# Optimization experiments

Measured on AMD Instinct MI355X. Metric: run time of the kernel, lower is better.

Reference implementation:

```python
"""Hybrid bidirectional encoder trunk (DEPTH layers) applied to two request batches with shared weights.

Inputs : x_prompt (BATCH, SEQ, D_MODEL), x_sample (DEC_BATCH, DEC_SEQ, D_MODEL), per-layer weights stacked on a leading DEPTH axis.
Outputs: (y_prompt (BATCH, SEQ, D_MODEL), y_sample (DEC_BATCH, DEC_SEQ, D_MODEL)).

Each layer (DeepNorm post-norm):
  x <- LN1(alpha*x + W_out [DiffAttn_ALiBi(x) ; BiMLSTM(x)])   (parallel head groups, one combined input projection)
  x <- LN2(alpha*x + ConvGatedFFN(x))
"""
import math
import jax, jax.numpy as jnp
from jax import lax

D_MODEL = 1024
BATCH = 16
SEQ = 4096
DEPTH = 2
DEC_BATCH = 32
DEC_SEQ = 2048

ATT_HEADS = 4
ATT_QK_DIM = 64
ATT_V_DIM = 128
ATT_WIDTH = ATT_HEADS * ATT_V_DIM
LSTM_HEADS = 4
LSTM_QK_DIM = 64
LSTM_V_DIM = 128
LSTM_WIDTH = LSTM_HEADS * LSTM_V_DIM
MIX_WIDTH = ATT_WIDTH + LSTM_WIDTH
N_GATES = 4 * LSTM_HEADS
COL_WIDTHS = (ATT_HEADS * 2 * ATT_QK_DIM,
              ATT_HEADS * 2 * ATT_QK_DIM,
              ATT_WIDTH,
              LSTM_HEADS * LSTM_QK_DIM,
              LSTM_HEADS * LSTM_QK_DIM,
              LSTM_WIDTH,
              LSTM_WIDTH,
              N_GATES)
IN_WIDTH = 512 + 512 + 512 + 256 + 256 + 512 + 512 + 16
V_COLS = ((1024, 1536), (2048, 2560))
D_FF = 2816
CONV_WIDTH = 3
Q_BLOCK = 128
CHUNK = 128
ALPHA = (2 * DEPTH) ** 0.25
BETA = (8 * DEPTH) ** -0.25
EPS = 1e-5


def _split_cols(proj):
    out, start = [], 0
    for w in COL_WIDTHS:
        out.append(proj[..., start:start + w])
        start += w
    return out


def _layer_norm(x, g, b):
    xf = x.astype(jnp.float32)
    mu = jnp.mean(xf, -1, keepdims=True)
    var = jnp.mean(jnp.square(xf - mu), -1, keepdims=True)
    y = (xf - mu) * lax.rsqrt(var + EPS) * g.astype(jnp.float32) + b.astype(jnp.float32)
    return y.astype(x.dtype)


def _head_rmsnorm(h, gain):
    B, S, H, dv = h.shape
    hf = h.astype(jnp.float32)
    hf = hf * lax.rsqrt(jnp.mean(hf * hf, -1, keepdims=True) + EPS)
    return hf.reshape(B, S, H * dv) * gain.astype(jnp.float32)


def _alibi_slopes(n):
    return jnp.power(2.0, -8.0 * jnp.arange(1, n + 1, dtype=jnp.float32) / n)


def _diff_attention(q, k, v, lam):
    B, S, H, _, dk = q.shape
    dv = v.shape[-1]
    nb = S // Q_BLOCK
    qb = (q * (dk ** -0.5)).reshape(B, nb, Q_BLOCK, H, 2, dk).transpose(1, 0, 2, 3, 4, 5)
    pos_k = jnp.arange(S, dtype=jnp.float32)
    slopes = _alibi_slopes(H)

    def block(args):
        qi, start = args
        pos_q = start + jnp.arange(Q_BLOCK, dtype=jnp.float32)
        bias = -slopes[:, None, None] * jnp.abs(pos_q[:, None] - pos_k[None, :])
        s = jnp.einsum('bqhcd,bshcd->bhcqs', qi, k, preferred_element_type=jnp.float32)
        p = jax.nn.softmax(s + bias[None, :, None], axis=-1)
        a = p[:, :, 0] - lam * p[:, :, 1]
        return jnp.einsum('bhqs,bshd->bqhd', a.astype(v.dtype), v)

    starts = jnp.arange(nb, dtype=jnp.float32) * Q_BLOCK
    out = lax.map(block, (qb, starts))
    return out.transpose(1, 0, 2, 3, 4).reshape(B, S, H, dv)


def _mlstm_direction(q, k, v, ig, lf):
    """Chunkwise stabilised mLSTM, one direction (increasing position).
    q,k: (B,H,S,dk) (k pre-scaled); v: (B,H,S,dv); ig: log input gate (B,H,S); lf: log forget gate (B,H,S).
    Returns h_tilde = C_t q_t / max(|n_t . q_t|, 1): (B,H,S,dv) float32."""
    B, H, S, dk = q.shape
    dv = v.shape[-1]
    L = CHUNK
    nc = S // L
    qc = q.reshape(B, H, nc, L, dk)
    kc = k.reshape(B, H, nc, L, dk)
    vc = v.reshape(B, H, nc, L, dv)
    igc = ig.reshape(B, H, nc, L)
    b = jnp.cumsum(lf.reshape(B, H, nc, L), axis=-1)
    g = b[..., -1]
    tri = jnp.tril(jnp.ones((L, L), dtype=bool))
    D = jnp.where(tri, b[..., :, None] - b[..., None, :] + igc[..., None, :], -jnp.inf)
    w_end = g[..., None] - b + igc
    m_loc = jnp.max(w_end, -1)
    e_end = jnp.exp(w_end - m_loc[..., None])
    ke = kc.astype(jnp.float32) * e_end[..., None]
    C_loc = jnp.einsum('bhcld,bhcle->bhcde', ke, vc.astype(jnp.float32))
    n_loc = jnp.sum(ke, axis=3)

    def step(carry, inp):
        C, n, m = carry
        Cl, nl, ml, gc = inp
        m_new = jnp.maximum(gc + m, ml)
        a = jnp.exp(gc + m - m_new)
        bb = jnp.exp(ml - m_new)
        C_new = a[..., None, None] * C + bb[..., None, None] * Cl
        n_new = a[..., None] * n + bb[..., None] * nl
        return (C_new, n_new, m_new), (C, n, m)

    init = (jnp.zeros((B, H, dk, dv), jnp.float32), jnp.zeros((B, H, dk), jnp.float32),
            jnp.zeros((B, H), jnp.float32))
    xs = (jnp.moveaxis(C_loc, 2, 0), jnp.moveaxis(n_loc, 2, 0),
          jnp.moveaxis(m_loc, 2, 0), jnp.moveaxis(g, 2, 0))
    _, (C_prev, n_prev, m_prev) = lax.scan(step, init, xs)
    C_prev = jnp.moveaxis(C_prev, 0, 2)
    n_prev = jnp.moveaxis(n_prev, 0, 2)
    m_prev = jnp.moveaxis(m_prev, 0, 2)

    inter_log = b + m_prev[..., None]
    m_out = jnp.maximum(inter_log, jnp.max(D, -1))
    e_inter = jnp.exp(inter_log - m_out)
    P = jnp.exp(D - m_out[..., None])
    qf = qc.astype(jnp.float32)
    sqk = jnp.einsum('bhcjd,bhcsd->bhcjs', qf, kc.astype(jnp.float32)) * P
    num = (e_inter[..., None] * jnp.einsum('bhcjd,bhcde->bhcje', qf, C_prev)
           + jnp.einsum('bhcjs,bhcse->bhcje', sqk, vc.astype(jnp.float32)))
    den = e_inter * jnp.einsum('bhcjd,bhcd->bhcj', qf, n_prev) + jnp.sum(sqk, -1)
    h = num / jnp.maximum(jnp.abs(den), jnp.exp(-m_out))[..., None]
    return h.reshape(B, H, S, dv)


def _mixer(x, w_in, gate_bias, lam_q1, lam_k1, lam_q2, lam_k2, att_g, lstm_g, w_out, lam_init):
    B, S, _ = x.shape
    aq, ak, av, lq, lk, lv, lo, lg = _split_cols(x @ w_in)
    lam = (jnp.exp(jnp.sum(lam_q1.astype(jnp.float32) * lam_k1.astype(jnp.float32)))
           - jnp.exp(jnp.sum(lam_q2.astype(jnp.float32) * lam_k2.astype(jnp.float32))) + lam_init)
    att = _diff_attention(aq.reshape(B, S, ATT_HEADS, 2, ATT_QK_DIM),
                          ak.reshape(B, S, ATT_HEADS, 2, ATT_QK_DIM),
                          av.reshape(B, S, ATT_HEADS, ATT_V_DIM), lam)
    att = _head_rmsnorm(att, att_g) * (1.0 - lam_init)
    q = lq.reshape(B, S, LSTM_HEADS, LSTM_QK_DIM).transpose(0, 2, 1, 3)
    k = (lk.reshape(B, S, LSTM_HEADS, LSTM_QK_DIM) * (LSTM_QK_DIM ** -0.5)).transpose(0, 2, 1, 3)
    v = lv.reshape(B, S, LSTM_HEADS, LSTM_V_DIM).transpose(0, 2, 1, 3)
    gates = (lg.astype(jnp.float32) + gate_bias.astype(jnp.float32)).reshape(B, S, 4, LSTM_HEADS)
    gates = gates.transpose(2, 0, 3, 1)
    ig_f, lf_f = gates[0], jax.nn.log_sigmoid(gates[1])
    ig_b, lf_b = gates[2], jax.nn.log_sigmoid(gates[3])
    h_f = _mlstm_direction(q, k, v, ig_f, lf_f)
    fl = lambda t: jnp.flip(t, axis=2)
    h_b = fl(_mlstm_direction(fl(q), fl(k), fl(v), fl(ig_b), fl(lf_b)))
    h = (h_f + h_b).transpose(0, 2, 1, 3)
    lstm = jax.nn.sigmoid(lo.astype(jnp.float32)) * _head_rmsnorm(h, lstm_g)
    mixed = jnp.concatenate([att, lstm], axis=-1).astype(x.dtype)
    return mixed @ w_out


def _conv_ffn(x, w_gu, conv_w, conv_b, w_down):
    S = x.shape[1]
    gu = x @ w_gu
    gate, up = gu[..., :D_FF], gu[..., D_FF:]
    half = CONV_WIDTH // 2
    gp = jnp.pad(gate, ((0, 0), (half, half), (0, 0)))
    conv = conv_b.astype(gate.dtype) + sum(gp[:, j:j + S] * conv_w[j] for j in range(CONV_WIDTH))
    hmid = jax.nn.gelu(conv.astype(jnp.float32), approximate=False) * up.astype(jnp.float32)
    return hmid.astype(x.dtype) @ w_down


def _trunk(x, w_in, gate_bias, lam_q1, lam_k1, lam_q2, lam_k2, att_norm_g, lstm_norm_g, w_out,
           ln1_g, ln1_b, w_gu, conv_w, conv_b, w_down, ln2_g, ln2_b):
    for l in range(DEPTH):
        lam_init = 0.8 - 0.6 * math.exp(-0.3 * l)
        mix = _mixer(x, w_in[l], gate_bias[l], lam_q1[l], lam_k1[l], lam_q2[l], lam_k2[l],
                     att_norm_g[l], lstm_norm_g[l], w_out[l], lam_init)
        x = _layer_norm(ALPHA * x + mix.astype(x.dtype), ln1_g[l], ln1_b[l])
        ffn = _conv_ffn(x, w_gu[l], conv_w[l], conv_b[l], w_down[l])
        x = _layer_norm(ALPHA * x + ffn.astype(x.dtype), ln2_g[l], ln2_b[l])
    return x


def setup_inputs(seed: int = 0) -> dict:
    key = jax.random.key(seed)
    ks = jax.random.split(key, 20)
    f32 = jnp.float32
    nrm = lambda k, shape: jax.random.normal(k, shape, f32)
    col = jnp.arange(IN_WIDTH)
    v_mask = ((col >= V_COLS[0][0]) & (col < V_COLS[0][1])) | ((col >= V_COLS[1][0]) & (col < V_COLS[1][1]))
    col_scale = jnp.where(v_mask, BETA, 1.0).astype(f32)
    w_in = nrm(ks[2], (DEPTH, D_MODEL, IN_WIDTH)) * (D_MODEL ** -0.5) * col_scale
    f_off = jnp.linspace(3.0, 6.0, LSTM_HEADS, dtype=f32)
    zero_h = jnp.zeros((LSTM_HEADS,), f32)
    gate_off = jnp.concatenate([zero_h, f_off, zero_h, f_off])
    gate_bias = gate_off + 0.1 * nrm(ks[3], (DEPTH, N_GATES))
    return {
        "x_prompt": nrm(ks[0], (BATCH, SEQ, D_MODEL)),
        "x_sample": nrm(ks[1], (DEC_BATCH, DEC_SEQ, D_MODEL)),
        "w_in": w_in,
        "gate_bias": gate_bias,
        "lam_q1": 0.1 * nrm(ks[4], (DEPTH, ATT_QK_DIM)),
        "lam_k1": 0.1 * nrm(ks[5], (DEPTH, ATT_QK_DIM)),
        "lam_q2": 0.1 * nrm(ks[6], (DEPTH, ATT_QK_DIM)),
        "lam_k2": 0.1 * nrm(ks[7], (DEPTH, ATT_QK_DIM)),
        "att_norm_g": 1.0 + 0.02 * nrm(ks[8], (DEPTH, ATT_WIDTH)),
        "lstm_norm_g": 1.0 + 0.02 * nrm(ks[9], (DEPTH, LSTM_WIDTH)),
        "w_out": nrm(ks[10], (DEPTH, MIX_WIDTH, D_MODEL)) * (MIX_WIDTH ** -0.5) * BETA,
        "ln1_g": 1.0 + 0.02 * nrm(ks[11], (DEPTH, D_MODEL)),
        "ln1_b": 0.02 * nrm(ks[12], (DEPTH, D_MODEL)),
        "w_gu": nrm(ks[13], (DEPTH, D_MODEL, 2 * D_FF)) * (D_MODEL ** -0.5) * BETA,
        "conv_w": nrm(ks[14], (DEPTH, CONV_WIDTH, D_FF)) * (CONV_WIDTH ** -0.5),
        "conv_b": 0.02 * nrm(ks[15], (DEPTH, D_FF)),
        "w_down": nrm(ks[16], (DEPTH, D_FF, D_MODEL)) * (D_FF ** -0.5) * BETA,
        "ln2_g": 1.0 + 0.02 * nrm(ks[17], (DEPTH, D_MODEL)),
        "ln2_b": 0.02 * nrm(ks[18], (DEPTH, D_MODEL)),
    }


def reference(x_prompt, x_sample, w_in, gate_bias, lam_q1, lam_k1, lam_q2, lam_k2, att_norm_g,
              lstm_norm_g, w_out, ln1_g, ln1_b, w_gu, conv_w, conv_b, w_down, ln2_g, ln2_b):
    y_prompt = _trunk(x_prompt, w_in, gate_bias, lam_q1, lam_k1, lam_q2, lam_k2, att_norm_g, lstm_norm_g,
                      w_out, ln1_g, ln1_b, w_gu, conv_w, conv_b, w_down, ln2_g, ln2_b)
    y_sample = _trunk(x_sample, w_in, gate_bias, lam_q1, lam_k1, lam_q2, lam_k2, att_norm_g, lstm_norm_g,
                      w_out, ln1_g, ln1_b, w_gu, conv_w, conv_b, w_down, ln2_g, ln2_b)
    return (y_prompt, y_sample)
```

## Files before the change

### kernel.hip

```cpp
#include <hip/hip_runtime.h>
#include <hip/hip_cooperative_groups.h>
#include <cstdio>
#include <cstdint>
namespace cg = cooperative_groups;

#ifndef PHMASK
#define PHMASK 0xffff
#endif
#ifndef MK_MULTI
#define MK_MULTI 0
#endif

#define LAS __attribute__((address_space(3)))
typedef unsigned short bf16_t;
typedef short bf16x8 __attribute__((ext_vector_type(8)));
typedef short s16x4 __attribute__((ext_vector_type(4)));
typedef float f32x2 __attribute__((ext_vector_type(2)));
typedef float f32x4 __attribute__((ext_vector_type(4)));
typedef float f32x8 __attribute__((ext_vector_type(8)));
typedef float f32x16 __attribute__((ext_vector_type(16)));
typedef unsigned u32x2 __attribute__((ext_vector_type(2)));
typedef unsigned u32x4 __attribute__((ext_vector_type(4)));

constexpr int DM = 1024, NPROJ = 3072, NPROJ_PAD = 3328, NIN = 3088, DFF = 2816, NGU = 5632;
constexpr int MT = 65536;
constexpr float ALPHA = 1.4142135623730951f, EPS = 1e-5f;
constexpr int LDS_BYTES = 147456;
constexpr int EPI_LDS = 131072;

constexpr size_t MiB = 1u << 20;
constexpr size_t WS_CTL = 0, CTL_BYTES = 1 * MiB;
constexpr size_t CTL_KMAX = 32768;
constexpr size_t CTL_C1IN = 65536, CTL_C2IN = 81920, CTL_C1GU = 98304, CTL_C2GU = 147456;
constexpr size_t WS_LAM = 1 * MiB;
constexpr size_t WS_WIN = 2 * MiB, WS_WOUT = 15 * MiB, WS_WGU = 19 * MiB, WS_WDN = 41 * MiB;
constexpr size_t WS_ST1 = 52 * MiB, WS_ST2 = 54 * MiB, WS_GATES = 56 * MiB, WS_EDGE = 60 * MiB;
constexpr size_t WS_XB = 80 * MiB, WS_MIXED = 208 * MiB, WS_PROJ = 336 * MiB, WS_END = 720 * MiB;

__device__ __forceinline__ unsigned cvt_pk_bf16(float lo, float hi) { unsigned r; asm volatile("v_cvt_pk_bf16_f32 %0, %1, %2" : "=v"(r) : "v"(lo), "v"(hi)); return r; }
__device__ __forceinline__ float bf2f(bf16_t b) { return __uint_as_float(((unsigned)b) << 16); }
__device__ __forceinline__ bf16_t f2bf(float f) { return (bf16_t)(cvt_pk_bf16(f, 0.f) & 0xffffu); }
__device__ __forceinline__ float gelu_erf(float v) {
    const float av = fabsf(v), t = __builtin_amdgcn_rcpf(av * 0.2316418882f + 1.0f);
    float q = t * 0.5307027145f + (-0.7265760135f); q = q * t + 0.7107068705f; q = q * t + (-0.142248368f); q = q * t + 0.127414796f; q = q * t;
    const float e = __builtin_amdgcn_exp2f((v * v) * (-0.72134752044f));
    const float m = v * (q * e);
    return v < 0.f ? m : v - m;
}
__device__ __forceinline__ int crow(int r, int hi) { return (r & 3) + 8 * (r >> 2) + 4 * hi; }
#define EPI_BAR() do { asm volatile("s_waitcnt lgkmcnt(0)" ::: "memory"); __builtin_amdgcn_s_barrier(); asm volatile("" ::: "memory"); } while (0)
#define SBAR() __builtin_amdgcn_sched_barrier(0)
__device__ __forceinline__ int opaque_tid() { int t = threadIdx.x; asm volatile("" : "+v"(t)); return t; }

namespace pg8 {
constexpr int BM = 256, BK = 64, HALF = 128, HTB = HALF * BK * 2, STAGE_BYTES = 8 * HTB, NXCD = 8, WGM = 8;
__host__ __device__ __forceinline__ int lds_byte(int r, int c) { const int st = (r >> 4) * 2 + (c >> 5), rr = r & 15, cc = c & 31, ob = rr * 64 + cc * 2; return st * 1024 + (ob ^ (((ob >> 9) & 1) << 5)); }
__host__ __device__ __forceinline__ void stage_rc(int b, int& R, int& C) { const int st = b / 1024, sb = b % 1024, swz = sb ^ (((sb >> 9) & 1) << 5); R = (st >> 1) * 16 + swz / 64; C = (st & 1) * 32 + (swz % 64) / 2; }
__host__ __device__ __forceinline__ int perm32(int rho) { const int n = rho >> 4, i = rho & 15; return 8 * (i >> 2) + 4 * n + (i & 3); }
struct Unit { int pm, pn; };
struct Gemm { const bf16_t* A; const bf16_t* Bt; int M, N, K; };
struct StaticOrder {
    int nM, nN, nwg, G, c;
    __host__ __device__ void init(int M, int N, int G_, int c_) { nM = M / BM; nN = N / BM; nwg = nM * nN; G = G_; c = c_; }
    __host__ __device__ bool next(int i, Unit& u) const {
        const long L = (long)i * G + c; if (L >= nwg) return false;
        int wgid = (int)L; { const int q = nwg / NXCD, r = nwg % NXCD, xcd = wgid % NXCD, off = wgid / NXCD; wgid = (xcd < r ? xcd * (q + 1) : r * (q + 1) + (xcd - r) * q) + off; }
        const int nig = WGM * nN, gid = wgid / nig, fm = gid * WGM, gsz = (nM - fm) < WGM ? (nM - fm) : WGM;
        u.pm = fm + ((wgid % nig) % gsz); u.pn = (wgid % nig) / gsz; return true;
    }
    __device__ __forceinline__ void a_ready(const Unit&) const {}
    __device__ __forceinline__ void done(const Unit&) const {}
};

template <class Epi, class Sched>
__device__ __forceinline__ void gemm_phase(LAS unsigned char* lds, const Gemm g, const Sched& S, const Epi& E) {
    const int tid = opaque_tid(), wid = __builtin_amdgcn_readfirstlane(tid >> 6), lane = tid & 63, wr = wid >> 2, wc = wid & 3, fr = lane & 15, fq = lane >> 4;
    const int K = g.K, nt = K / BK;
    unsigned voffA[2], voffB[2];
#pragma unroll
    for (int i = 0; i < 2; ++i) { int R, C; stage_rc(tid * 16 + i * 8192, R, C); const int Rb = Epi::PERM ? ((R & ~31) + perm32(R & 31)) : R;
        voffA[i] = (unsigned)(R * K + C) * 2u; voffB[i] = (unsigned)(Rb * K + C) * 2u; }
    const size_t kstep = (size_t)(BK * 2);
    const size_t hstep = (size_t)HALF * K * 2;
    const size_t tstep = 2 * hstep;
    const unsigned ldsw = (unsigned)wid * 1024u;
    const int aoff = lds_byte(wr * 64 + fr, fq * 8), boff = lds_byte(wc * 32 + fr, fq * 8);
#define PG8_SA(b, h) (((b) * 2 + (h)) * HTB)
#define PG8_SB(b, h) ((4 + (b) * 2 + (h)) * HTB)
#define PG8_STAGE(bufoff, gbase, voff) do { _Pragma("unroll") for (int _i = 0; _i < 2; ++_i) \
        __builtin_amdgcn_global_load_lds((const unsigned*)((const char*)(gbase) + (voff)[_i]), (LAS unsigned*)(lds + (bufoff) + ldsw + _i * 8192), 16, 0, 0); } while (0)
#define PG8_LDA(dst, b, h) do { _Pragma("unroll") for (int m = 0; m < 4; ++m) _Pragma("unroll") for (int k = 0; k < 2; ++k) dst[m][k] = *(const LAS bf16x8*)(lds + PG8_SA(b, h) + aoff + m * 2048 + k * 1024); } while (0)
#define PG8_LDB(dst, b, h) do { _Pragma("unroll") for (int n = 0; n < 2; ++n) _Pragma("unroll") for (int k = 0; k < 2; ++k) dst[n][k] = *(const LAS bf16x8*)(lds + PG8_SB(b, h) + boff + n * 2048 + k * 1024); } while (0)
#define PG8_MMA(ai, bj, At, Bt) do { __builtin_amdgcn_s_setprio(1); _Pragma("unroll") for (int m = 0; m < 4; ++m) _Pragma("unroll") for (int n = 0; n < 2; ++n) _Pragma("unroll") for (int k = 0; k < 2; ++k) \
        acc[ai][bj][m][n] = __builtin_amdgcn_mfma_f32_16x16x32_bf16(Bt[n][k], At[m][k], acc[ai][bj][m][n], 0, 0, 0); __builtin_amdgcn_s_setprio(0); } while (0)
#define PG8_WAIT_V(n) asm volatile("s_waitcnt vmcnt(" #n ")" ::: "memory")
#define PG8_WAIT_L(n) asm volatile("s_waitcnt lgkmcnt(" #n ")" ::: "memory")
#define PG8_BAR __builtin_amdgcn_s_barrier()
#define PG8_SCHED __builtin_amdgcn_sched_barrier(0)
    Unit cur, nxt; int ui = 0;
    if (!S.next(0, cur)) return;
    f32x4 acc[2][2][4][2];
#pragma unroll
    for (int a = 0; a < 2; ++a)
#pragma unroll
        for (int b = 0; b < 2; ++b)
#pragma unroll
            for (int m = 0; m < 4; ++m)
#pragma unroll
                for (int n = 0; n < 2; ++n) acc[a][b][m][n] = (f32x4){0.f, 0.f, 0.f, 0.f};
    bf16x8 At[4][2], B0[2][2], B1[2][2];
    const char* cA = (const char*)g.A + (size_t)cur.pm * tstep; const char* cB = (const char*)g.Bt + (size_t)cur.pn * tstep;
    PG8_STAGE(PG8_SB(0, 0), cB, voffB); PG8_STAGE(PG8_SB(0, 1), cB + hstep, voffB); PG8_STAGE(PG8_SA(0, 0), cA, voffA); PG8_STAGE(PG8_SA(0, 1), cA + hstep, voffA);
    if (wr == 1) PG8_BAR;
    PG8_WAIT_V(2); PG8_BAR;
    PG8_STAGE(PG8_SB(1, 0), cB + kstep, voffB); PG8_STAGE(PG8_SA(1, 0), cA + kstep, voffA); PG8_STAGE(PG8_SB(1, 1), cB + hstep + kstep, voffB);
    PG8_WAIT_V(6); PG8_BAR;
    for (;;) {
        const bool has_next = S.next(ui + 1, nxt);
        const char* nA = has_next ? (const char*)g.A + (size_t)nxt.pm * tstep : cA; const char* nB = has_next ? (const char*)g.Bt + (size_t)nxt.pn * tstep : cB;
        for (int t = 0; t < nt; t += 2) {
            const bool last = (t == nt - 2);
            const char* a1 = cA + (size_t)(t + 1) * kstep;
            const char* a2 = last ? nA : cA + (size_t)(t + 2) * kstep; const char* b2 = last ? nB : cB + (size_t)(t + 2) * kstep;
            const char* a3 = a2 + kstep; const char* b3 = b2 + kstep;
            PG8_LDB(B0, 0, 0); PG8_LDB(B1, 0, 1); PG8_SCHED; PG8_LDA(At, 0, 0); PG8_STAGE(PG8_SA(1, 1), a1 + hstep, voffA);
            PG8_WAIT_V(8); PG8_WAIT_L(0); PG8_BAR; PG8_MMA(0, 0, At, B0); PG8_MMA(0, 1, At, B1); PG8_BAR; PG8_SCHED;
            PG8_LDA(At, 0, 1); PG8_STAGE(PG8_SB(0, 0), b2, voffB); PG8_STAGE(PG8_SB(0, 1), b2 + hstep, voffB); PG8_STAGE(PG8_SA(0, 0), a2, voffA);
            PG8_WAIT_V(8); PG8_WAIT_L(0); PG8_BAR; PG8_MMA(1, 0, At, B0); PG8_MMA(1, 1, At, B1); PG8_BAR; PG8_SCHED;
            PG8_LDB(B0, 1, 0); PG8_LDB(B1, 1, 1); PG8_SCHED; PG8_LDA(At, 1, 0); PG8_STAGE(PG8_SA(0, 1), a2 + hstep, voffA);
            PG8_WAIT_V(8); PG8_WAIT_L(0); PG8_BAR; PG8_MMA(0, 0, At, B0); PG8_MMA(0, 1, At, B1); PG8_BAR; PG8_SCHED;
            PG8_LDA(At, 1, 1); PG8_STAGE(PG8_SB(1, 0), b3, voffB); PG8_STAGE(PG8_SB(1, 1), b3 + hstep, voffB); PG8_STAGE(PG8_SA(1, 0), a3, voffA);
            PG8_WAIT_V(8); PG8_WAIT_L(0); PG8_BAR; PG8_MMA(1, 0, At, B0); PG8_MMA(1, 1, At, B1); PG8_BAR; PG8_SCHED;
        }
        if (wr == 0) PG8_BAR;
        E(acc, cur, wr, wc, fr, fq);
        if (!has_next) break;
#pragma unroll
        for (int a = 0; a < 2; ++a)
#pragma unroll
            for (int b = 0; b < 2; ++b)
#pragma unroll
                for (int m = 0; m < 4; ++m)
#pragma unroll
                    for (int n = 0; n < 2; ++n) acc[a][b][m][n] = (f32x4){0.f, 0.f, 0.f, 0.f};
        cur = nxt; cA = nA; cB = nB; ++ui;
        if (wr == 1) PG8_BAR;
    }
    PG8_WAIT_V(0);
    PG8_BAR;
#undef PG8_SA
#undef PG8_SB
#undef PG8_STAGE
#undef PG8_LDA
#undef PG8_LDB
#undef PG8_MMA
#undef PG8_WAIT_V
#undef PG8_WAIT_L
#undef PG8_BAR
#undef PG8_SCHED
}
}

__device__ __forceinline__ void row_stats(const f32x2* st, int row, float& mu, float& rstd) {
    const f32x4 a = *(const f32x4*)(st + (size_t)row * 4), b = *(const f32x4*)(st + (size_t)row * 4 + 2);
    const float s = (a[0] + a[2]) + (b[0] + b[2]), q = (a[1] + a[3]) + (b[1] + b[3]);
    mu = s * (1.f / 1024.f); const float var = fmaxf(q * (1.f / 1024.f) - mu * mu, 0.f); rstd = rsqrtf(var + EPS);
}

__device__ __forceinline__ void tile_stats_to_lds(const f32x2* st, int row0, LAS f32x2* S, int tid) {
    if (tid < 256) { float mu, rstd; row_stats(st, row0 + tid, mu, rstd); S[tid] = (f32x2){mu, rstd}; }
    EPI_BAR();
}
struct EpiProj {
    static constexpr bool PERM = true;
    bf16_t* O; float* gates; const float* gate_bias; const f32x2* stats; const float* c1; const float* c2; LAS f32x2* S;
    __device__ __forceinline__ void operator()(f32x4 (&acc)[2][2][4][2], const pg8::Unit& u, int wr, int wc, int fr, int fq) const {
        asm volatile("" : "+v"(fr), "+v"(fq));
        const int colt = u.pn * 256 + wc * 32 + 8 * fq;
        if (stats) tile_stats_to_lds(stats, u.pm * 256, S, (wr * 4 + wc) * 64 + fq * 16 + fr);
        f32x4 c1v[2][2], c2v[2][2];
#pragma unroll
        for (int bj = 0; bj < 2; ++bj)
#pragma unroll
            for (int n = 0; n < 2; ++n) {
                if (stats) { c1v[bj][n] = *(const f32x4*)(c1 + colt + bj * 128 + 4 * n); c2v[bj][n] = *(const f32x4*)(c2 + colt + bj * 128 + 4 * n); }
                else { c1v[bj][n] = (f32x4){0.f, 0.f, 0.f, 0.f}; c2v[bj][n] = (f32x4){0.f, 0.f, 0.f, 0.f}; } }
        const float sc = (u.pn < 2 || u.pn == 7) ? 0.125f : 1.0f;
#pragma unroll
        for (int ai = 0; ai < 2; ++ai)
#pragma unroll
            for (int m = 0; m < 4; ++m) {
                const int row = u.pm * 256 + ai * 128 + wr * 64 + m * 16 + fr;
                float mu = 0.f, rstd = 1.f; if (stats) { const f32x2 sr = S[ai * 128 + wr * 64 + m * 16 + fr]; mu = sr.x; rstd = sr.y; }
                if (u.pn < 12) {
#pragma unroll
                    for (int bj = 0; bj < 2; ++bj) {
                        const f32x4 v0 = ((acc[ai][bj][m][0] - mu * c1v[bj][0]) * rstd + c2v[bj][0]) * sc, v1 = ((acc[ai][bj][m][1] - mu * c1v[bj][1]) * rstd + c2v[bj][1]) * sc;
                        u32x4 w; w.x = cvt_pk_bf16(v0[0], v0[1]); w.y = cvt_pk_bf16(v0[2], v0[3]); w.z = cvt_pk_bf16(v1[0], v1[1]); w.w = cvt_pk_bf16(v1[2], v1[3]);
                        *(u32x4*)(O + (size_t)row * NPROJ + colt + bj * 128) = w; }
                } else if (wc == 0 && fq < 2) {
#pragma unroll
                    for (int n = 0; n < 2; ++n) {
                        const f32x4 gb = *(const f32x4*)(gate_bias + 8 * fq + 4 * n);
                        *(f32x4*)(gates + (size_t)row * 16 + 8 * fq + 4 * n) = (acc[ai][0][m][n] - mu * c1v[0][n]) * rstd + c2v[0][n] + gb; }
                }
            }
    }
};

struct EpiRes {
    static constexpr bool PERM = false;
    const float* xin; float* v; const f32x2* st_in; const float* g_in; const float* b_in; f32x2* st_out; bf16_t* xb; LAS f32x2* P; LAS f32x2* S;
    __device__ __forceinline__ void operator()(f32x4 (&acc)[2][2][4][2], const pg8::Unit& u, int wr, int wc, int fr, int fq) const {
        asm volatile("" : "+v"(fr), "+v"(fq));
        const int colb = u.pn * 256 + wc * 32 + 4 * fq;
        if (!xin) tile_stats_to_lds(st_in, u.pm * 256, S, (wr * 4 + wc) * 64 + fq * 16 + fr);
        f32x4 gv[2][2], bv[2][2];
#pragma unroll
        for (int bj = 0; bj < 2; ++bj)
#pragma unroll
            for (int n = 0; n < 2; ++n) {
                if (!xin) { gv[bj][n] = *(const f32x4*)(g_in + colb + bj * 128 + n * 16); bv[bj][n] = *(const f32x4*)(b_in + colb + bj * 128 + n * 16); }
                else { gv[bj][n] = (f32x4){1.f, 1.f, 1.f, 1.f}; bv[bj][n] = (f32x4){0.f, 0.f, 0.f, 0.f}; } }
#pragma unroll
        for (int ai = 0; ai < 2; ++ai)
#pragma unroll
            for (int m = 0; m < 4; ++m) {
                const int rl = ai * 128 + wr * 64 + m * 16 + fr; const int row = u.pm * 256 + rl;
                float mu = 0.f, rstd = 1.f; if (!xin) { const f32x2 sr = S[rl]; mu = sr.x; rstd = sr.y; }
                const float* src = xin ? xin : v;
                float s = 0.f, q = 0.f;
#pragma unroll
                for (int bj = 0; bj < 2; ++bj)
#pragma unroll
                    for (int n = 0; n < 2; ++n) {
                        const size_t off = (size_t)row * DM + colb + bj * 128 + n * 16;
                        const f32x4 xv = *(const f32x4*)(src + off);
                        const f32x4 xp = (xv - mu) * rstd * gv[bj][n] + bv[bj][n];
                        const f32x4 o = xp * ALPHA + acc[ai][bj][m][n];
                        *(f32x4*)(v + off) = o;
                        if (xb) { u32x2 w; w.x = cvt_pk_bf16(o[0], o[1]); w.y = cvt_pk_bf16(o[2], o[3]); *(u32x2*)(xb + off) = w; }
                        s += (o[0] + o[1]) + (o[2] + o[3]); q += (o[0] * o[0] + o[1] * o[1]) + (o[2] * o[2] + o[3] * o[3]);
                    }
                s += __shfl_xor(s, 16); s += __shfl_xor(s, 32); q += __shfl_xor(q, 16); q += __shfl_xor(q, 32);
                if (fq == 0) P[rl * 4 + wc] = (f32x2){s, q};
            }
        EPI_BAR();
        const int tid = (wr * 4 + wc) * 64 + fq * 16 + fr;
        if (tid < 256) {
            const f32x2 a = P[tid * 4 + 0], b = P[tid * 4 + 1], c = P[tid * 4 + 2], d = P[tid * 4 + 3];
            st_out[(size_t)(u.pm * 256 + tid) * 4 + u.pn] = (f32x2){(a.x + b.x) + (c.x + d.x), (a.y + b.y) + (c.y + d.y)};
        }
    }
};

struct EpiGU {
    static constexpr bool PERM = false;
    bf16_t* hmid; float* edge; const f32x2* stats; const float* c1; const float* c2; const float* cw; const float* cb; LAS float* halo; LAS f32x2* S;
    __device__ __forceinline__ void operator()(f32x4 (&acc)[2][2][4][2], const pg8::Unit& u, int wr, int wc, int fr, int fq) const {
        asm volatile("" : "+v"(fr), "+v"(fq));
        const int colb = wc * 32 + 4 * fq; const int lane = fq * 16 + fr;
        const int jch0 = u.pn * 128 + colb;
        tile_stats_to_lds(stats, u.pm * 256, S, (wr * 4 + wc) * 64 + lane);
        u32x2 gk[2][4][2], uk[2][4][2];
        {
            f32x4 c1v[2][2], c2v[2][2];
#pragma unroll
            for (int bj = 0; bj < 2; ++bj)
#pragma unroll
                for (int n = 0; n < 2; ++n) { c1v[bj][n] = *(const f32x4*)(c1 + u.pn * 256 + bj * 128 + colb + 16 * n); c2v[bj][n] = *(const f32x4*)(c2 + u.pn * 256 + bj * 128 + colb + 16 * n); }
#pragma unroll
            for (int ai = 0; ai < 2; ++ai)
#pragma unroll
                for (int m = 0; m < 4; ++m) {
                    const f32x2 sr = S[ai * 128 + wr * 64 + m * 16 + fr]; const float mu = sr.x, rstd = sr.y;
                    const int blk = ai * 2 + wr;
#pragma unroll
                    for (int n = 0; n < 2; ++n) {
                        const f32x4 gv = (acc[ai][0][m][n] - mu * c1v[0][n]) * rstd + c2v[0][n];
                        const f32x4 uv = (acc[ai][1][m][n] - mu * c1v[1][n]) * rstd + c2v[1][n];
                        gk[ai][m][n].x = cvt_pk_bf16(gv[0], gv[1]); gk[ai][m][n].y = cvt_pk_bf16(gv[2], gv[3]);
                        uk[ai][m][n].x = cvt_pk_bf16(uv[0], uv[1]); uk[ai][m][n].y = cvt_pk_bf16(uv[2], uv[3]);
                        if (m == 0) {
                            if (fr == 0) *(LAS u32x2*)(halo + (blk * 2 + 0) * 128 + (colb + 16 * n) / 2) = gk[ai][m][n];
                            if (ai == 0 && wr == 0 && fr <= 1) *(f32x4*)(edge + ((size_t)u.pm * 6 + fr) * DFF + jch0 + 16 * n) = gv;
                            if (ai == 0 && wr == 0 && fr == 0) *(f32x4*)(edge + ((size_t)u.pm * 6 + 4) * DFF + jch0 + 16 * n) = uv;
                        }
                        if (m == 3) {
                            if (fr == 15) *(LAS u32x2*)(halo + (blk * 2 + 1) * 128 + (colb + 16 * n) / 2) = gk[ai][m][n];
                            if (ai == 1 && wr == 1 && fr >= 14) *(f32x4*)(edge + ((size_t)u.pm * 6 + 2 + (fr - 14)) * DFF + jch0 + 16 * n) = gv;
                            if (ai == 1 && wr == 1 && fr == 15) *(f32x4*)(edge + ((size_t)u.pm * 6 + 5) * DFF + jch0 + 16 * n) = uv;
                        }
                    }
                    SBAR();
                }
        }
        EPI_BAR(); SBAR();
#define BLO(x) __uint_as_float((x) << 16)
#define BHI(x) __uint_as_float((x) & 0xffff0000u)
#pragma unroll
        for (int n = 0; n < 2; ++n) {
            const f32x4 w0 = *(const f32x4*)(cw + jch0 + 16 * n), w1 = *(const f32x4*)(cw + DFF + jch0 + 16 * n), w2 = *(const f32x4*)(cw + 2 * DFF + jch0 + 16 * n), cbv = *(const f32x4*)(cb + jch0 + 16 * n);
#pragma unroll
            for (int ai = 0; ai < 2; ++ai) {
                const int blk = ai * 2 + wr;
                u32x2 top = (u32x2){0u, 0u}, bot = (u32x2){0u, 0u};
                if (blk > 0) top = *(const LAS u32x2*)(halo + ((blk - 1) * 2 + 1) * 128 + (colb + 16 * n) / 2);
                if (blk < 3) bot = *(const LAS u32x2*)(halo + ((blk + 1) * 2 + 0) * 128 + (colb + 16 * n) / 2);
                u32x2 hk[4];
#pragma unroll
                for (int w = 0; w < 2; ++w) {
                    unsigned a_[4], b_[4], c_[4], d_[4];
#pragma unroll
                    for (int m = 0; m < 4; ++m) { const unsigned gv = gk[ai][m][n][w];
                        a_[m] = (unsigned)__shfl((int)gv, (lane - 1) & 63); b_[m] = (unsigned)__shfl((int)gv, (lane + 15) & 63);
                        c_[m] = (unsigned)__shfl((int)gv, (lane + 1) & 63); d_[m] = (unsigned)__shfl((int)gv, (lane - 15) & 63); }
#pragma unroll
                    for (int m = 0; m < 4; ++m) {
                        const unsigned prev = (fr > 0) ? a_[m] : (m > 0 ? b_[m > 0 ? m - 1 : 0] : top[w]);
                        const unsigned next = (fr < 15) ? c_[m] : (m < 3 ? d_[m < 3 ? m + 1 : 3] : bot[w]);
                        const unsigned cur = gk[ai][m][n][w], upw = uk[ai][m][n][w];
                        const float cv0 = cbv[2 * w] + w0[2 * w] * BLO(prev) + w1[2 * w] * BLO(cur) + w2[2 * w] * BLO(next);
                        const float cv1 = cbv[2 * w + 1] + w0[2 * w + 1] * BHI(prev) + w1[2 * w + 1] * BHI(cur) + w2[2 * w + 1] * BHI(next);
                        hk[m][w] = cvt_pk_bf16(gelu_erf(cv0) * BLO(upw), gelu_erf(cv1) * BHI(upw));
                    }
                    SBAR();
                }
#pragma unroll
                for (int m = 0; m < 4; ++m) {
                    const int rl = ai * 128 + wr * 64 + m * 16 + fr;
                    if (rl != 0 && rl != 255) *(u32x2*)(hmid + (size_t)(u.pm * 256 + rl) * DFF + jch0 + 16 * n) = hk[m];
                }
                SBAR();
            }
        }
#undef BLO
#undef BHI
    }
};

namespace att {
constexpr int KVBLK = 64, SHM_V = 16384, SHM_K = 16384, WS_OFF = 73728, OB_PITCH = 132;
constexpr float THR = 8.f;
#define KSWZ(row, colB) ((row) * 256 + ((colB) ^ (((row) & 7) << 4)))
__device__ __forceinline__ void alibi(f32x16& p0, f32x16& p1, float t0, float nslope) {
#pragma unroll
    for (int r = 0; r < 16; ++r) { const float kr = (float)((r & 3) + 8 * (r >> 2));
        p0[r] = fmaf(nslope, fabsf(t0 - kr), p0[r]); p1[r] = fmaf(nslope, fabsf(t0 - kr - 32.f), p1[r]); }
}
__device__ __forceinline__ void partialSM(f32x16& p0, f32x16& p1, float& m_reg, float& mn, float& alpha) {
    constexpr float C = 1.4426950408889634f;
    float pmax = p0[0];
#pragma unroll
    for (int r = 1; r < 16; ++r) pmax = fmaxf(pmax, p0[r]);
#pragma unroll
    for (int r = 0; r < 16; ++r) pmax = fmaxf(pmax, p1[r]);
    { auto rr = __builtin_amdgcn_permlane32_swap(__float_as_uint(pmax), __float_as_uint(pmax), false, false);
      pmax = fmaxf(__uint_as_float(rr[0]), __uint_as_float(rr[1])); }
    if (__builtin_expect(__all(pmax - m_reg <= THR), 1)) { mn = m_reg; alpha = 1.f; }
    else { mn = fmaxf(m_reg, pmax); alpha = __builtin_amdgcn_exp2f((m_reg - mn) * C); m_reg = mn; }
    const float mnC = -mn * C;
#pragma unroll
    for (int r = 0; r < 16; ++r) p0[r] = fmaf(p0[r], C, mnC);
#pragma unroll
    for (int r = 0; r < 16; ++r) p1[r] = fmaf(p1[r], C, mnC);
#pragma unroll
    for (int r = 0; r < 16; ++r) p0[r] = __builtin_amdgcn_exp2f(p0[r]);
}
__device__ __forceinline__ void finishSM(f32x16& p0, f32x16& p1, float alpha, float& l_reg, bf16x8& pa0, bf16x8& pa1, bf16x8& pa2, bf16x8& pa3) {
#pragma unroll
    for (int r = 0; r < 16; ++r) p1[r] = __builtin_amdgcn_exp2f(p1[r]);
    float ps = 0;
#pragma unroll
    for (int r = 0; r < 16; ++r) ps += p0[r];
#pragma unroll
    for (int r = 0; r < 16; ++r) ps += p1[r];
    { auto rr = __builtin_amdgcn_permlane32_swap(__float_as_uint(ps), __float_as_uint(ps), false, false);
      ps = __uint_as_float(rr[0]) + __uint_as_float(rr[1]); }
    l_reg = l_reg * alpha + ps;
#define PK4(P, BASE, OUT) do { unsigned a0 = cvt_pk_bf16(P[BASE + 0], P[BASE + 1]), a1 = cvt_pk_bf16(P[BASE + 2], P[BASE + 3]);   \
    unsigned b0 = cvt_pk_bf16(P[BASE + 4], P[BASE + 5]), b1 = cvt_pk_bf16(P[BASE + 6], P[BASE + 7]);                              \
    auto r0 = __builtin_amdgcn_permlane32_swap(a0, b0, false, false); auto r1 = __builtin_amdgcn_permlane32_swap(a1, b1, false, false); \
    u32x4 w = {r0[0], r1[0], r0[1], r1[1]}; OUT = *reinterpret_cast<bf16x8*>(&w); } while (0)
    PK4(p0, 0, pa0); PK4(p0, 8, pa1); PK4(p1, 0, pa2); PK4(p1, 8, pa3);
#undef PK4
}
__device__ __forceinline__ void qkt(f32x16& p0, f32x16& p1, const LAS char* Ks, const bf16x8* qr, int r32, int hi, int c) {
    p0 = f32x16{}; p1 = f32x16{};
#pragma unroll
    for (int d0 = 0; d0 < 4; ++d0) { const int cb = ((c * 4 + d0) * 16 + hi * 8) * 2;
        const bf16x8 b0 = *reinterpret_cast<const LAS bf16x8*>(Ks + KSWZ(r32, cb));
        const bf16x8 b1 = *reinterpret_cast<const LAS bf16x8*>(Ks + KSWZ(32 + r32, cb));
        p0 = __builtin_amdgcn_mfma_f32_32x32x16_bf16(b0, qr[d0], p0, 0, 0, 0);
        p1 = __builtin_amdgcn_mfma_f32_32x32x16_bf16(b1, qr[d0], p1, 0, 0, 0); }
}
__device__ __forceinline__ int v_st(int k, int c) { const int kk = (k & ~0xC) | ((k & 4) << 1) | ((k & 8) >> 1); return ((kk >> 3) * 4 + (c >> 5)) * 512 + ((kk & 7) * 32 + (c & 31)) * 2; }
__device__ __forceinline__ int v_rd_base(int lane) { return ((lane & 3) << 3) | (((lane >> 2) & 3) << 6) | (((lane >> 4) & 1) << 5) | (((lane >> 5) & 1) << 8); }
constexpr int v_rd_off(int d0, int ks, int half) { return d0 * 512 + ks * 4096 + half * 2048; }
template <int OFF> __device__ __forceinline__ s16x4 tr_read(int vb) {
    s16x4 r; asm volatile("ds_read_b64_tr_b16 %0, %1 offset:%2" : "=&v"(r) : "v"(vb), "i"(OFF) : "memory"); return r;
}
template <int D0> __device__ __forceinline__ void pv_one(f32x16& od, int vb, bf16x8 pa0, bf16x8 pa1, bf16x8 pa2, bf16x8 pa3) {
    const s16x4 l0 = tr_read<v_rd_off(D0, 0, 0)>(vb), h0 = tr_read<v_rd_off(D0, 0, 1)>(vb), l1 = tr_read<v_rd_off(D0, 1, 0)>(vb), h1 = tr_read<v_rd_off(D0, 1, 1)>(vb);
    const s16x4 l2 = tr_read<v_rd_off(D0, 2, 0)>(vb), h2 = tr_read<v_rd_off(D0, 2, 1)>(vb), l3 = tr_read<v_rd_off(D0, 3, 0)>(vb), h3 = tr_read<v_rd_off(D0, 3, 1)>(vb);
    asm volatile("s_waitcnt lgkmcnt(0)" ::: "memory"); SBAR();
#define PK(L, H) (bf16x8){L[0], L[1], L[2], L[3], H[0], H[1], H[2], H[3]}
    od = __builtin_amdgcn_mfma_f32_32x32x16_bf16(pa0, PK(l0, h0), od, 0, 0, 0);
    od = __builtin_amdgcn_mfma_f32_32x32x16_bf16(pa1, PK(l1, h1), od, 0, 0, 0);
    od = __builtin_amdgcn_mfma_f32_32x32x16_bf16(pa2, PK(l2, h2), od, 0, 0, 0);
    od = __builtin_amdgcn_mfma_f32_32x32x16_bf16(pa3, PK(l3, h3), od, 0, 0, 0);
#undef PK
}
__device__ __forceinline__ void pv_d0(f32x16* o, int vb, bf16x8 pa0, bf16x8 pa1, bf16x8 pa2, bf16x8 pa3) {
    pv_one<0>(o[0], vb, pa0, pa1, pa2, pa3); pv_one<1>(o[1], vb, pa0, pa1, pa2, pa3); pv_one<2>(o[2], vb, pa0, pa1, pa2, pa3); pv_one<3>(o[3], vb, pa0, pa1, pa2, pa3);
}

__device__ __forceinline__ void attn_unit(const bf16_t* __restrict__ proj, bf16_t* __restrict__ mixed, const float* __restrict__ att_g,
                                          int seq, long row0, int h, int qb, float lam, float nslope, float oscale, float kmax2, LAS char* lds) {
    const int tid = opaque_tid(), wid = tid >> 6, lane = tid & 63, r32 = lane & 31, hi = lane >> 5, c = wid >> 2, wq = wid & 3;
    LAS char* V_lds = lds; LAS char* K_lds = lds + 2 * SHM_V;
    LAS float* ws = (LAS float*)(lds + WS_OFF) + wid * 64; LAS float* li_l = ws; LAS float* al_l = ws + 32;
    float m_reg = -1e30f, l_reg = 0; f32x16 o[4] = {}; bf16x8 qr[4];
    const int qrow = qb * 128 + wq * 32 + r32;
    const bf16_t* Qw = proj + (size_t)(row0 + qrow) * NPROJ + h * 128 + c * 64 + hi * 8;
#pragma unroll
    for (int d0 = 0; d0 < 4; ++d0) qr[d0] = *reinterpret_cast<const bf16x8*>(Qw + d0 * 16);
    int tlo, NT;
    {
        float qs = 0.f;
#pragma unroll
        for (int d0 = 0; d0 < 4; ++d0)
#pragma unroll
            for (int e = 0; e < 8; ++e) { const float qv = bf2f((bf16_t)qr[d0][e]); qs += qv * qv; }
        qs += __shfl_xor(qs, 32);
#pragma unroll
        for (int o = 1; o < 32; o <<= 1) qs = fmaxf(qs, __shfl_xor(qs, o));
        if (lane == 0) ws[0] = qs;
        __syncthreads();
        float qm = 0.f;
#pragma unroll
        for (int w = 0; w < 8; ++w) qm = fmaxf(qm, ((LAS float*)(lds + WS_OFF))[w * 64]);
        const float smax = sqrtf(qm * kmax2) * 1.01f + 1e-3f;
        const float dstar = (36.0f + 2.0f * smax) / (-nslope);
        const int ntall = seq / KVBLK;
        int lo = (int)floorf(((float)(qb * 128) - dstar) * (1.0f / 64.0f)), hi_t = (int)floorf(((float)(qb * 128 + 127) + dstar) * (1.0f / 64.0f));
        lo = lo < 0 ? 0 : lo; hi_t = hi_t > ntall - 1 ? ntall - 1 : hi_t;
        if (((hi_t - lo + 1) & 1) != 0) { if (hi_t < ntall - 1) ++hi_t; else --lo; }
        tlo = lo; NT = hi_t - lo + 1;
    }
    const bf16_t* Kh = proj + (size_t)(row0 + tlo * KVBLK) * NPROJ + 512 + h * 128; const bf16_t* Vh = proj + (size_t)(row0 + tlo * KVBLK) * NPROJ + 1024 + h * 128;
    const int sr = tid >> 4, sc = (tid & 15) * 8, vst0 = v_st(sr, sc), vst1 = v_st(32 + sr, sc);
    const int vb0 = (int)(uintptr_t)V_lds + v_rd_base(lane);
    const float qposf = (float)(qrow - 4 * hi - tlo * KVBLK);
    struct { bf16x8 vs0, vs1, ks0, ks1; } sr_[2];
#define SLOAD(i, k0) do { sr_[i].vs0 = *reinterpret_cast<const bf16x8*>(&Vh[(size_t)((k0) + sr) * NPROJ + sc]); sr_[i].vs1 = *reinterpret_cast<const bf16x8*>(&Vh[(size_t)((k0) + 32 + sr) * NPROJ + sc]); \
    sr_[i].ks0 = *reinterpret_cast<const bf16x8*>(&Kh[(size_t)((k0) + sr) * NPROJ + sc]); sr_[i].ks1 = *reinterpret_cast<const bf16x8*>(&Kh[(size_t)((k0) + 32 + sr) * NPROJ + sc]); } while (0)
#define SWRITE(b, i) do { *(LAS bf16x8*)(V_lds + (b) * SHM_V + vst0) = sr_[i].vs0;          \
    *(LAS bf16x8*)(V_lds + (b) * SHM_V + vst1) = sr_[i].vs1; const int kc = sc * 2;               \
    *(LAS bf16x8*)(K_lds + (b) * SHM_K + KSWZ(sr, kc)) = sr_[i].ks0;                       \
    *(LAS bf16x8*)(K_lds + (b) * SHM_K + KSWZ(32 + sr, kc)) = sr_[i].ks1; } while (0)
#define SWAIT() asm volatile("s_waitcnt vmcnt(4)" ::: "memory")
#define RESC(a) do { if (__any((a) < 1.f)) { if (hi == 0) al_l[r32] = (a); asm volatile("s_waitcnt lgkmcnt(0)" ::: "memory"); \
    for (int d = 0; d < 4; ++d) for (int r = 0; r < 16; ++r) o[d][r] *= al_l[crow(r, hi)]; } } while (0)
    f32x16 pA0, pA1, pB0, pB1; float mnA, mnB, alA, alB; bf16x8 pa0, pa1, pa2, pa3;
    constexpr int SE = 0, SO = 1;
    SLOAD(SE, 0); asm volatile("s_waitcnt vmcnt(0)" ::: "memory"); SWRITE(0, SE); __syncthreads();
    qkt(pA0, pA1, K_lds, qr, r32, hi, c); alibi(pA0, pA1, qposf, nslope); partialSM(pA0, pA1, m_reg, mnA, alA);
    SLOAD(SO, KVBLK); if (2 < NT) SLOAD(SE, 2 * KVBLK);
    SWAIT(); SWRITE(1, SO); __syncthreads();
    for (int j = 1; j + 1 < NT; j += 2) {
        SBAR(); qkt(pB0, pB1, K_lds + SHM_K, qr, r32, hi, c);
        finishSM(pA0, pA1, alA, l_reg, pa0, pa1, pa2, pa3); SBAR();
        SLOAD(SO, (j + 2) * KVBLK); SBAR();
        pv_d0(o, vb0, pa0, pa1, pa2, pa3); alibi(pB0, pB1, qposf - (float)(j * KVBLK), nslope); partialSM(pB0, pB1, m_reg, mnB, alB);
        __syncthreads(); SWAIT(); SWRITE(0, SE);
        RESC(alB); __syncthreads();
        SBAR(); qkt(pA0, pA1, K_lds, qr, r32, hi, c);
        finishSM(pB0, pB1, alB, l_reg, pa0, pa1, pa2, pa3); SBAR();
        if (j + 3 < NT) SLOAD(SE, (j + 3) * KVBLK); SBAR();
        pv_d0(o, vb0 + SHM_V, pa0, pa1, pa2, pa3); alibi(pA0, pA1, qposf - (float)((j + 1) * KVBLK), nslope); partialSM(pA0, pA1, m_reg, mnA, alA);
        __syncthreads(); SWAIT(); SWRITE(1, SO);
        RESC(alA); __syncthreads();
    }
    SBAR(); qkt(pB0, pB1, K_lds + SHM_K, qr, r32, hi, c);
    finishSM(pA0, pA1, alA, l_reg, pa0, pa1, pa2, pa3); SBAR();
    pv_d0(o, vb0, pa0, pa1, pa2, pa3); alibi(pB0, pB1, qposf - (float)((NT - 1) * KVBLK), nslope); partialSM(pB0, pB1, m_reg, mnB, alB);
    __syncthreads(); RESC(alB);
    finishSM(pB0, pB1, alB, l_reg, pa0, pa1, pa2, pa3); SBAR();
    pv_d0(o, vb0 + SHM_V, pa0, pa1, pa2, pa3);
    if (hi == 0) li_l[r32] = l_reg; asm volatile("s_waitcnt lgkmcnt(0)" ::: "memory");
    float rli[16];
#pragma unroll
    for (int r = 0; r < 16; ++r) rli[r] = __builtin_amdgcn_rcpf(li_l[crow(r, hi)]);
    __syncthreads();
    LAS float* OB = (LAS float*)lds;
    if (c == 1) {
#pragma unroll
        for (int r = 0; r < 16; ++r) { const int orow = wq * 32 + crow(r, hi);
#pragma unroll
            for (int d0 = 0; d0 < 4; ++d0) OB[orow * OB_PITCH + d0 * 32 + r32] = o[d0][r] * rli[r]; }
    }
    __syncthreads();
    if (c == 0) {
        float gcol[4];
#pragma unroll
        for (int d0 = 0; d0 < 4; ++d0) gcol[d0] = att_g[h * 128 + d0 * 32 + r32] * oscale;
#pragma unroll
        for (int r = 0; r < 16; ++r) { const int orow = wq * 32 + crow(r, hi);
            float dv[4]; float ss = 0.f;
#pragma unroll
            for (int d0 = 0; d0 < 4; ++d0) { dv[d0] = o[d0][r] * rli[r] - lam * OB[orow * OB_PITCH + d0 * 32 + r32]; ss += dv[d0] * dv[d0]; }
            ss += __shfl_xor(ss, 1); ss += __shfl_xor(ss, 2); ss += __shfl_xor(ss, 4); ss += __shfl_xor(ss, 8); ss += __shfl_xor(ss, 16);
            const float rs = rsqrtf(ss * (1.f / 128.f) + EPS);
            bf16_t* orp = mixed + (size_t)(row0 + qb * 128 + orow) * DM + h * 128 + r32;
#pragma unroll
            for (int d0 = 0; d0 < 4; ++d0) orp[d0 * 32] = f2bf(dv[d0] * rs * gcol[d0]); }
    }
    __syncthreads();
#undef SLOAD
#undef SWRITE
#undef SWAIT
#undef RESC
}
}

namespace ml {
constexpr int QP = 192, VP = 320, SP = 272, CP = 320;
constexpr int OFF_Q = 0, OFF_K = 24576, OFF_KE = 49152, OFF_V = 73728, OFF_C = 114688, OFF_VEC = 135168;
constexpr int V_U = 0, V_MX = 128, V_EINT = 256, V_EEND = 384, V_EMO = 512, V_QN = 640, V_RS = 768, V_GI = 896, V_GF = 1024, V_NST = 1152, V_NPART = 1216, V_SCAL = 1728;
constexpr int HS_PITCH = 132;
__device__ __forceinline__ s16x4 trr(unsigned addr) { s16x4 r; asm volatile("ds_read_b64_tr_b16 %0, %1" : "=&v"(r) : "v"(addr) : "memory"); return r; }
#define TRWAIT2(a, b) asm volatile("s_waitcnt lgkmcnt(0)" : "+v"(a), "+v"(b) :: "memory")
#define TRWAIT4(a, b, c, d) asm volatile("s_waitcnt lgkmcnt(0)" : "+v"(a), "+v"(b), "+v"(c), "+v"(d) :: "memory")
#define CAT(L, H) (bf16x8){L[0], L[1], L[2], L[3], H[0], H[1], H[2], H[3]}
__device__ __forceinline__ float logsig(float x) { return fminf(x, 0.f) - log1pf(expf(-fabsf(x))); }

__device__ __forceinline__ void mlstm_item(const bf16_t* __restrict__ proj, const float* __restrict__ gates, bf16_t* mixed, const float* __restrict__ lstm_g,
                                           int seq, long row0, int h, LAS unsigned char* lds) {
    const int tid0 = opaque_tid();
    LAS float* vec = (LAS float*)(lds + OFF_VEC);
    const unsigned lbase = (unsigned)(uintptr_t)lds;
    const int nc = seq / 128;
    constexpr float L2E = 1.4426950408889634f;
    for (int dir = 0; dir < 2; ++dir) {
        f32x16 Cst = {};
        if (tid0 < 64) vec[V_NST + tid0] = 0.f;
        float m_state = 0.f;
        __syncthreads();
        for (int cc = 0; cc < nc; ++cc) {
            int tid = tid0; asm volatile("" : "+v"(tid));
            const int wid = tid >> 6, lane = tid & 63, r = lane & 31, hh = lane >> 5, i16 = lane & 15, q4 = i16 >> 2, p4 = i16 & 3, blk = (lane >> 4) & 1;
            const int rb = wid >> 1, ch = wid & 1, db = wid >> 2, eb = wid & 3;
            const int c = dir ? nc - 1 - cc : cc;
            const long cbase = row0 + (long)c * 128;
#define POS(j) (cbase + (dir ? 127 - (j) : (j)))
#pragma unroll
            for (int i = 0; i < 2; ++i) { const int chunk = tid + 512 * i, j = chunk >> 3, c8 = chunk & 7; const bf16_t* src = proj + (size_t)POS(j) * NPROJ + h * 64 + c8 * 8;
                *(LAS bf16x8*)(lds + OFF_Q + j * QP + c8 * 16) = *(const bf16x8*)(src + 1536);
                *(LAS bf16x8*)(lds + OFF_K + j * QP + c8 * 16) = *(const bf16x8*)(src + 1792); }
#pragma unroll
            for (int i = 0; i < 4; ++i) { const int chunk = tid + 512 * i, j = chunk >> 4, c16 = chunk & 15;
                *(LAS bf16x8*)(lds + OFF_V + j * VP + c16 * 16) = *(const bf16x8*)(proj + (size_t)POS(j) * NPROJ + 2048 + h * 128 + c16 * 8); }
            if (tid < 128) { const float* gp = gates + (size_t)POS(tid) * 16; vec[V_GI + tid] = gp[(dir ? 8 : 0) + h]; vec[V_GF + tid] = gp[(dir ? 12 : 4) + h]; }
#pragma unroll
            for (int i = 0; i < 16; ++i) *(LAS bf16_t*)(lds + OFF_C + (32 * db + crow(i, hh)) * CP + (32 * eb + r) * 2) = f2bf(Cst[i]);
            __syncthreads();
            if (wid == 0) {
                const float gf0 = vec[V_GF + 2 * lane], gf1 = vec[V_GF + 2 * lane + 1], gi0 = vec[V_GI + 2 * lane], gi1 = vec[V_GI + 2 * lane + 1];
                const float lf0 = logsig(gf0), lf1 = logsig(gf1);
                float incl = lf0 + lf1;
#pragma unroll
                for (int d = 1; d < 64; d <<= 1) { const float t = __shfl_up(incl, d); if (lane >= d) incl += t; }
                const float b1 = incl, b0 = incl - lf1, g = __shfl(incl, 63);
                const float u0 = gi0 - b0, u1 = gi1 - b1;
                float cm = fmaxf(u0, u1);
#pragma unroll
                for (int d = 1; d < 64; d <<= 1) { const float t = __shfl_up(cm, d); if (lane >= d) cm = fmaxf(cm, t); }
                float excl = __shfl_up(cm, 1); if (lane == 0) excl = -INFINITY;
                const float cmx0 = fmaxf(excl, u0), cmx1 = cm, umax = __shfl(cm, 63);
                const float mp = m_state, mx0 = fmaxf(mp, cmx0), mx1 = fmaxf(mp, cmx1);
                vec[V_U + 2 * lane] = u0; vec[V_U + 2 * lane + 1] = u1; vec[V_MX + 2 * lane] = mx0; vec[V_MX + 2 * lane + 1] = mx1;
                vec[V_EINT + 2 * lane] = expf(mp - mx0); vec[V_EINT + 2 * lane + 1] = expf(mp - mx1);
                vec[V_EEND + 2 * lane] = expf(u0 - umax); vec[V_EEND + 2 * lane + 1] = expf(u1 - umax);
                vec[V_EMO + 2 * lane] = expf(-(b0 + mx0)); vec[V_EMO + 2 * lane + 1] = expf(-(b1 + mx1));
                const float m_loc = g + umax, m_new = fmaxf(g + mp, m_loc);
                if (lane == 0) { vec[V_SCAL] = expf(g + mp - m_new); vec[V_SCAL + 1] = expf(m_loc - m_new); }
                m_state = m_new;
            }
            bf16x8 qa[4];
#pragma unroll
            for (int ks = 0; ks < 4; ++ks) qa[ks] = *(const LAS bf16x8*)(lds + OFF_Q + (32 * rb + r) * QP + (16 * ks + 8 * hh) * 2);
            f32x16 Sv[2] = {}, Ov[2] = {};
#pragma unroll
            for (int t = 0; t < 2; ++t) {
                if (2 * ch + t <= rb) {
#pragma unroll
                    for (int ks = 0; ks < 4; ++ks) { const bf16x8 kb = *(const LAS bf16x8*)(lds + OFF_K + (64 * ch + 32 * t + r) * QP + (16 * ks + 8 * hh) * 2);
                        Sv[t] = __builtin_amdgcn_mfma_f32_32x32x16_bf16(qa[ks], kb, Sv[t], 0, 0, 0); } }
#pragma unroll
                for (int ks = 0; ks < 4; ++ks) { const unsigned a0 = lbase + OFF_C + (16 * ks + 8 * hh + q4) * CP + (64 * ch + 32 * t + 16 * blk + 4 * p4) * 2;
                    s16x4 lo = trr(a0), hi4 = trr(a0 + 4 * CP); TRWAIT2(lo, hi4);
                    Ov[t] = __builtin_amdgcn_mfma_f32_32x32x16_bf16(qa[ks], CAT(lo, hi4), Ov[t], 0, 0, 0); }
            }
            { const int j = tid >> 2, part = tid & 3; float s = 0.f;
#pragma unroll
              for (int k2 = 0; k2 < 2; ++k2) { const bf16x8 qv = *(const LAS bf16x8*)(lds + OFF_Q + j * QP + (16 * part + 8 * k2) * 2);
#pragma unroll
                  for (int e = 0; e < 8; ++e) s += bf2f((bf16_t)qv[e]) * vec[V_NST + 16 * part + 8 * k2 + e]; }
              s += __shfl_xor(s, 1); s += __shfl_xor(s, 2); if (part == 0) vec[V_QN + j] = s; }
            __syncthreads();
#pragma unroll
            for (int i = 0; i < 2; ++i) { const int chunk = tid + 512 * i, j = chunk >> 3, c8 = chunk & 7; const float ee = vec[V_EEND + j];
                const bf16x8 kv = *(const LAS bf16x8*)(lds + OFF_K + j * QP + c8 * 16); u32x4 w;
                w.x = cvt_pk_bf16(bf2f((bf16_t)kv[0]) * ee, bf2f((bf16_t)kv[1]) * ee); w.y = cvt_pk_bf16(bf2f((bf16_t)kv[2]) * ee, bf2f((bf16_t)kv[3]) * ee);
                w.z = cvt_pk_bf16(bf2f((bf16_t)kv[4]) * ee, bf2f((bf16_t)kv[5]) * ee); w.w = cvt_pk_bf16(bf2f((bf16_t)kv[6]) * ee, bf2f((bf16_t)kv[7]) * ee);
                *(LAS u32x4*)(lds + OFF_KE + j * QP + c8 * 16) = w; }
            {
                const float us0 = vec[V_U + 64 * ch + r] * L2E, us1 = vec[V_U + 64 * ch + 32 + r] * L2E;
#pragma unroll
                for (int i = 0; i < 16; ++i) { const int j = 32 * rb + crow(i, hh); const float mxj = vec[V_MX + j] * L2E, ei = vec[V_EINT + j];
                    const int s0 = 64 * ch + r, s1 = s0 + 32;
                    Sv[0][i] = (s0 <= j) ? Sv[0][i] * __builtin_amdgcn_exp2f(us0 - mxj) : 0.f;
                    Sv[1][i] = (s1 <= j) ? Sv[1][i] * __builtin_amdgcn_exp2f(us1 - mxj) : 0.f;
                    Ov[0][i] *= ei; Ov[1][i] *= ei; }
            }
            __syncthreads();
#pragma unroll
            for (int t = 0; t < 2; ++t)
#pragma unroll
                for (int i = 0; i < 16; ++i) *(LAS bf16_t*)(lds + OFF_Q + (32 * rb + crow(i, hh)) * SP + (64 * ch + 32 * t + r) * 2) = f2bf(Sv[t][i]);
            __syncthreads();
#pragma unroll 1
            for (int ks = 0; ks < 2 * (rb + 1); ++ks) {
                const bf16x8 a = *(const LAS bf16x8*)(lds + OFF_Q + (32 * rb + r) * SP + (16 * ks + 8 * hh) * 2);
                const unsigned a0 = lbase + OFF_V + (16 * ks + 8 * hh + q4) * VP + (64 * ch + 16 * blk + 4 * p4) * 2;
                s16x4 l0 = trr(a0), h0 = trr(a0 + 4 * VP), l1 = trr(a0 + 64), h1 = trr(a0 + 4 * VP + 64); TRWAIT4(l0, h0, l1, h1);
                Ov[0] = __builtin_amdgcn_mfma_f32_32x32x16_bf16(a, CAT(l0, h0), Ov[0], 0, 0, 0);
                Ov[1] = __builtin_amdgcn_mfma_f32_32x32x16_bf16(a, CAT(l1, h1), Ov[1], 0, 0, 0);
            }
            { const int j = tid >> 2, part = tid & 3; float s = 0.f;
#pragma unroll
              for (int k4 = 0; k4 < 4; ++k4) { const bf16x8 sv = *(const LAS bf16x8*)(lds + OFF_Q + j * SP + (32 * part + 8 * k4) * 2);
#pragma unroll
                  for (int e = 0; e < 8; ++e) s += bf2f((bf16_t)sv[e]); }
              s += __shfl_xor(s, 1); s += __shfl_xor(s, 2); if (part == 0) vec[V_RS + j] = s; }
            f32x16 Cl = {};
#pragma unroll 2
            for (int ks = 0; ks < 8; ++ks) {
                const unsigned aa = lbase + OFF_KE + (16 * ks + 8 * hh + q4) * QP + (32 * db + 16 * blk + 4 * p4) * 2;
                const unsigned ab = lbase + OFF_V + (16 * ks + 8 * hh + q4) * VP + (32 * eb + 16 * blk + 4 * p4) * 2;
                s16x4 la = trr(aa), ha = trr(aa + 4 * QP), lb = trr(ab), hb = trr(ab + 4 * VP); TRWAIT4(la, ha, lb, hb);
                Cl = __builtin_amdgcn_mfma_f32_32x32x16_bf16(CAT(la, ha), CAT(lb, hb), Cl, 0, 0, 0);
            }
            const float sa = vec[V_SCAL], sb = vec[V_SCAL + 1];
#pragma unroll
            for (int i = 0; i < 16; ++i) Cst[i] = sa * Cst[i] + sb * Cl[i];
            { const int d = tid & 63, part = tid >> 6; float s = 0.f;
#pragma unroll
              for (int k = 0; k < 16; ++k) s += bf2f(*(const LAS bf16_t*)(lds + OFF_KE + (16 * part + k) * QP + d * 2));
              vec[V_NPART + part * 64 + d] = s; }
            __syncthreads();
            if (tid < 64) { float nl = 0.f;
#pragma unroll
                for (int p = 0; p < 8; ++p) nl += vec[V_NPART + p * 64 + tid];
                vec[V_NST + tid] = sa * vec[V_NST + tid] + sb * nl; }
            LAS float* HS = (LAS float*)lds;
#pragma unroll
            for (int i = 0; i < 16; ++i) { const int j = 32 * rb + crow(i, hh);
                const float den = vec[V_EINT + j] * vec[V_QN + j] + vec[V_RS + j];
                const float scl = 1.0f / fmaxf(fabsf(den), vec[V_EMO + j]);
                bf16_t* op = mixed + (size_t)POS(j) * DM + 512 + h * 128 + 64 * ch + r;
                if (dir == 0) { op[0] = f2bf(Ov[0][i] * scl); op[32] = f2bf(Ov[1][i] * scl); }
                else { HS[j * HS_PITCH + 64 * ch + r] = Ov[0][i] * scl + bf2f(op[0]); HS[j * HS_PITCH + 64 * ch + 32 + r] = Ov[1][i] * scl + bf2f(op[32]); } }
            if (dir == 1) {
                __syncthreads();
                const int j = tid >> 2, part = tid & 3; float ss = 0.f;
#pragma unroll
                for (int k = 0; k < 8; ++k) { const f32x4 x = *(const LAS f32x4*)(HS + j * HS_PITCH + 32 * part + 4 * k);
                    ss += (x[0] * x[0] + x[1] * x[1]) + (x[2] * x[2] + x[3] * x[3]); }
                ss += __shfl_xor(ss, 1); ss += __shfl_xor(ss, 2);
                const float rs = rsqrtf(ss * (1.f / 128.f) + EPS);
                const bf16_t* lop = proj + (size_t)POS(j) * NPROJ + 2560 + h * 128 + 32 * part;
                bf16_t* op = mixed + (size_t)POS(j) * DM + 512 + h * 128 + 32 * part;
                const float* gp = lstm_g + h * 128 + 32 * part;
#pragma unroll
                for (int k = 0; k < 4; ++k) { const bf16x8 lo8 = *(const bf16x8*)(lop + 8 * k); float ov[8];
                    const f32x4 xa = *(const LAS f32x4*)(HS + j * HS_PITCH + 32 * part + 8 * k), xb4 = *(const LAS f32x4*)(HS + j * HS_PITCH + 32 * part + 8 * k + 4);
                    const float hv8[8] = {xa[0], xa[1], xa[2], xa[3], xb4[0], xb4[1], xb4[2], xb4[3]};
#pragma unroll
                    for (int e = 0; e < 8; ++e) { const float lg = bf2f((bf16_t)lo8[e]); const float sg = 1.0f / (1.0f + expf(-lg)); ov[e] = sg * hv8[e] * rs * gp[8 * k + e]; }
                    u32x4 w; w.x = cvt_pk_bf16(ov[0], ov[1]); w.y = cvt_pk_bf16(ov[2], ov[3]); w.z = cvt_pk_bf16(ov[4], ov[5]); w.w = cvt_pk_bf16(ov[6], ov[7]);
                    *(u32x4*)(op + 8 * k) = w; }
            }
            __syncthreads();
#undef POS
        }
        __threadfence(); __syncthreads();
    }
}
}

struct Args {
    const float* xin[2]; const float* w_in; const float* gate_bias; const float* lam_q1; const float* lam_k1; const float* lam_q2; const float* lam_k2;
    const float* att_g; const float* lstm_g; const float* w_out; const float* ln1_g; const float* ln1_b; const float* w_gu; const float* conv_w; const float* conv_b;
    const float* w_down; const float* ln2_g; const float* ln2_b; float* out; unsigned char* ws; int ph_lo, ph_hi;
};
constexpr int NPHASE = 31;

__device__ __forceinline__ void transpose_item(const float* W, int K, int N, bf16_t* WT, int gu_map, const float* g, const float* b, float* c1, float* c2, LAS float* scr, int item, int lane) {
    const int nblk = (N + 31) / 32, kb = item / nblk, nb = item % nblk, k0 = 64 * kb, n0 = 32 * nb;
    const int ncol = n0 + (lane & 31); const bool okc = ncol < N;
    float a1 = 0.f, a2 = 0.f;
#pragma unroll 8
    for (int i = 0; i < 32; ++i) { const int kk = 2 * i + (lane >> 5); float w = okc ? W[(size_t)(k0 + kk) * N + ncol] : 0.f;
        if (g) { a2 += w * b[k0 + kk]; w *= g[k0 + kk]; a1 += bf2f(f2bf(w)); }
        scr[kk * 33 + (lane & 31)] = w; }
    asm volatile("s_waitcnt lgkmcnt(0)" ::: "memory");
    if (g) { a1 += __shfl_xor(a1, 32); a2 += __shfl_xor(a2, 32); }
    const int c = lane & 7;
#pragma unroll
    for (int j = 0; j < 4; ++j) { const int nl = (lane >> 3) + 8 * j; const int n = n0 + nl; const LAS float* s = scr + (8 * c) * 33 + nl;
        u32x4 o; o.x = cvt_pk_bf16(s[0 * 33], s[1 * 33]); o.y = cvt_pk_bf16(s[2 * 33], s[3 * 33]); o.z = cvt_pk_bf16(s[4 * 33], s[5 * 33]); o.w = cvt_pk_bf16(s[6 * 33], s[7 * 33]);
        if (n < N) { int rowm = n; if (gu_map) { const int n2 = n < DFF ? n : n - DFF; rowm = 256 * (n2 >> 7) + (n < DFF ? 0 : 128) + (n2 & 127); }
            *(u32x4*)(WT + (size_t)rowm * K + k0 + 8 * c) = o; } }
    if (g && lane < 32 && okc) { int rowm = ncol; if (gu_map) { const int n2 = ncol < DFF ? ncol : ncol - DFF; rowm = 256 * (n2 >> 7) + (ncol < DFF ? 0 : 128) + (n2 & 127); }
        atomicAdd(c1 + rowm, a1); atomicAdd(c2 + rowm, a2); }
    asm volatile("s_waitcnt lgkmcnt(0)" ::: "memory");
}

__device__ __forceinline__ void cvt_rows(const float* x, bf16_t* xb, int gtid, int nthr) {
    for (size_t i = gtid; i < (size_t)MT * DM / 8; i += nthr) {
        const f32x4 a = *(const f32x4*)(x + i * 8), b = *(const f32x4*)(x + i * 8 + 4);
        u32x4 w; w.x = cvt_pk_bf16(a[0], a[1]); w.y = cvt_pk_bf16(a[2], a[3]); w.z = cvt_pk_bf16(b[0], b[1]); w.w = cvt_pk_bf16(b[2], b[3]);
        *(u32x4*)(xb + i * 8) = w; }
}

__global__ void __launch_bounds__(512, 2) fwd(Args args) {
    extern __shared__ __attribute__((aligned(16))) unsigned char lds_raw[];
    LAS unsigned char* lds = (LAS unsigned char*)lds_raw;
    for (int ph = args.ph_lo; ph < args.ph_hi; ++ph) {
        if (ph > args.ph_lo) cg::this_grid().sync();
        const int tid = opaque_tid(), lane = tid & 63, wave = __builtin_amdgcn_readfirstlane(tid >> 6);
        const int G = gridDim.x, gtid = blockIdx.x * 512 + tid, nthr = G * 512;
        unsigned char* ws = args.ws; asm volatile("" : "+s"(ws));
        bf16_t* XB = (bf16_t*)(ws + WS_XB); bf16_t* MIXED = (bf16_t*)(ws + WS_MIXED); bf16_t* PROJ = (bf16_t*)(ws + WS_PROJ); bf16_t* HMID = PROJ;
        float* GATES = (float*)(ws + WS_GATES); float* EDGE = (float*)(ws + WS_EDGE);
        f32x2* ST1 = (f32x2*)(ws + WS_ST1); f32x2* ST2 = (f32x2*)(ws + WS_ST2);
        float* LAMV = (float*)(ws + WS_LAM);
        float* C1IN = (float*)(ws + CTL_C1IN); float* C2IN = (float*)(ws + CTL_C2IN); float* C1GU = (float*)(ws + CTL_C1GU); float* C2GU = (float*)(ws + CTL_C2GU);
        unsigned* QCNT = (unsigned*)(ws + WS_CTL);
        if ((PHMASK & 1) && ph == 0) {
            LAS float* scr = (LAS float*)(lds + wave * 8448);
            const int gw = blockIdx.x * 8 + wave, NGW = G * 8;
            constexpr int I_IN = 16 * 97, I_OUT = 16 * 32, I_GU = 16 * 176, I_DN = 44 * 32, I_L = I_IN + I_OUT + I_GU + I_DN;
            for (int it = gw; it < 2 * I_L; it += NGW) {
                const int l = it / I_L; int r = it % I_L;
                if (r < I_IN) { transpose_item(args.w_in + (size_t)l * DM * NIN, DM, NIN, (bf16_t*)(ws + WS_WIN) + (size_t)l * NPROJ_PAD * DM, 0,
                                               l ? args.ln2_g : nullptr, l ? args.ln2_b : nullptr, C1IN, C2IN, scr, r, lane); continue; } r -= I_IN;
                if (r < I_OUT) { transpose_item(args.w_out + (size_t)l * DM * DM, DM, DM, (bf16_t*)(ws + WS_WOUT) + (size_t)l * DM * DM, 0, nullptr, nullptr, nullptr, nullptr, scr, r, lane); continue; } r -= I_OUT;
                if (r < I_GU) { transpose_item(args.w_gu + (size_t)l * DM * NGU, DM, NGU, (bf16_t*)(ws + WS_WGU) + (size_t)l * NGU * DM, 1,
                                               args.ln1_g + l * DM, args.ln1_b + l * DM, C1GU + l * NGU, C2GU + l * NGU, scr, r, lane); continue; } r -= I_GU;
                transpose_item(args.w_down + (size_t)l * DFF * DM, DFF, DM, (bf16_t*)(ws + WS_WDN) + (size_t)l * DM * DFF, 0, nullptr, nullptr, nullptr, nullptr, scr, r, lane);
            }
            for (int i = gtid; i < 2 * (NPROJ_PAD - NIN) * DM / 8; i += nthr) { const int l = i / ((NPROJ_PAD - NIN) * DM / 8), o = i % ((NPROJ_PAD - NIN) * DM / 8);
                *(u32x4*)((bf16_t*)(ws + WS_WIN) + (size_t)l * NPROJ_PAD * DM + (size_t)NIN * DM + (size_t)o * 8) = (u32x4){0u, 0u, 0u, 0u}; }
            if (blockIdx.x == 0 && wave == 0) {
                for (int l = 0; l < 2; ++l) {
                    float s1 = args.lam_q1[l * 64 + lane] * args.lam_k1[l * 64 + lane], s2 = args.lam_q2[l * 64 + lane] * args.lam_k2[l * 64 + lane];
#pragma unroll
                    for (int o = 1; o < 64; o <<= 1) { s1 += __shfl_xor(s1, o); s2 += __shfl_xor(s2, o); }
                    const float lam_init = 0.8f - 0.6f * expf(-0.3f * (float)l);
                    if (lane == 0) LAMV[l] = expf(s1) - expf(s2) + lam_init;
                }
            }
            cvt_rows(args.xin[0], XB, gtid, nthr);
            continue;
        }
        const int trunk = (ph - 1) / 15, pp = (ph - 1) % 15;
        const int seq = trunk ? 2048 : 4096, nseq = trunk ? 32 : 16;
        float* V = args.out + (size_t)trunk * MT * DM;
        if ((PHMASK & 256) && pp == 14) {
            const float* g = args.ln2_g + DM; const float* b = args.ln2_b + DM;
            for (size_t i = gtid; i < (size_t)MT * DM / 4; i += nthr) { const int row = (int)(i >> 8), col = (int)(i & 255) * 4;
                float mu, rstd; row_stats(ST2, row, mu, rstd);
                const f32x4 x = *(const f32x4*)(V + i * 4), gv = *(const f32x4*)(g + col), bv = *(const f32x4*)(b + col);
                *(f32x4*)(V + i * 4) = (x - mu) * rstd * gv + bv; }
            if (trunk == 0) cvt_rows(args.xin[1], XB, gtid, nthr);
            continue;
        }
        const int l = pp / 7, sp0 = pp % 7, sp = sp0 == 0 ? 0 : sp0 - 1;
        unsigned* KMAX = (unsigned*)(ws + CTL_KMAX) + (trunk * 2 + l) * 128;
        if (sp0 == 1) {
            const int gw = blockIdx.x * 8 + wave, NGW = G * 8;
            for (int chunk = gw; chunk < MT / 32; chunk += NGW) {
                float mx = 0.f;
                for (int i = 0; i < 32; ++i) { const bf16x8 kv = *(const bf16x8*)(PROJ + (size_t)(chunk * 32 + i) * NPROJ + 512 + lane * 8); float ss = 0.f;
#pragma unroll
                    for (int e = 0; e < 8; ++e) { const float x = bf2f((bf16_t)kv[e]); ss += x * x; }
                    ss += __shfl_xor(ss, 1); ss += __shfl_xor(ss, 2); ss += __shfl_xor(ss, 4); mx = fmaxf(mx, ss); }
                if ((lane & 7) == 0) atomicMax(KMAX + ((chunk * 32) / seq) * 4 + (lane >> 4), __float_as_uint(mx));
            }
        } else if ((PHMASK & 2) && sp == 0) {
            pg8::Gemm g{XB, (const bf16_t*)(ws + WS_WIN) + (size_t)l * NPROJ_PAD * DM, MT, NPROJ_PAD, DM};
            pg8::StaticOrder S; S.init(MT, NPROJ_PAD, G, (int)blockIdx.x);
            EpiProj E{PROJ, GATES, args.gate_bias + l * 16, l ? ST2 : nullptr, C1IN, C2IN, (LAS f32x2*)(lds + EPI_LDS + 8192)};
            pg8::gemm_phase<EpiProj, pg8::StaticOrder>(lds, g, S, E);
        } else if ((PHMASK & 12) && sp == 1) {
            unsigned* qc = QCNT + (size_t)((trunk * 2 + l) * 8) * 64;
            const int myx = (int)(__builtin_amdgcn_s_getreg((3 << 11) | 20) & 7);
            const int npair = nseq / 2, nqb = seq / 128, nitems = npair * (1 + nqb);
            const float lam = LAMV[l]; const float lam_init = 0.8f - 0.6f * expf(-0.3f * (float)l);
            LAS int* sitem = (LAS int*)(lds + LDS_BYTES - 64);
            for (int qq = 0; qq < 8; ++qq) {
                const int x = (myx + qq) & 7;
                for (;;) {
                    if (tid == 0) sitem[0] = (int)atomicAdd(qc + 64 * x, 1u);
                    __syncthreads();
                    const int item = sitem[0];
                    __syncthreads();
                    if (item >= nitems) break;
                    const int nbh = nseq / 8;
                    if ((PHMASK & 4) && item < npair) {
                        const int h = 3 - item / nbh, b = ((x - 2 * h) & 7) + 8 * (item % nbh);
                        ml::mlstm_item(PROJ, GATES, MIXED, args.lstm_g + l * 512, seq, (long)b * seq, h, lds);
                    } else if (PHMASK & 8) {
                        const int a = item - npair, pi = a / nqb, qb = a % nqb, h = 3 - pi / nbh, b = ((x - 2 * h) & 7) + 8 * (pi % nbh);
                        const float slope = exp2f(-2.0f * (float)(h + 1));
                        att::attn_unit(PROJ, MIXED, args.att_g + l * 512, seq, (long)b * seq, h, qb, lam, -slope, 1.0f - lam_init, __uint_as_float(KMAX[b * 4 + h]), (LAS char*)lds);
                    }
                }
            }
        } else if ((PHMASK & 16) && sp == 2) {
            pg8::Gemm g{MIXED, (const bf16_t*)(ws + WS_WOUT) + (size_t)l * DM * DM, MT, DM, DM};
            pg8::StaticOrder S; S.init(MT, DM, G, (int)blockIdx.x);
            EpiRes E{l ? nullptr : args.xin[trunk], V, ST2, args.ln2_g, args.ln2_b, ST1, XB, (LAS f32x2*)(lds + EPI_LDS), (LAS f32x2*)(lds + EPI_LDS + 8192)};
            pg8::gemm_phase<EpiRes, pg8::StaticOrder>(lds, g, S, E);
        } else if ((PHMASK & 32) && sp == 3) {
            pg8::Gemm g{XB, (const bf16_t*)(ws + WS_WGU) + (size_t)l * NGU * DM, MT, NGU, DM};
            pg8::StaticOrder S; S.init(MT, NGU, G, (int)blockIdx.x);
            EpiGU E{HMID, EDGE, ST1, C1GU + l * NGU, C2GU + l * NGU, args.conv_w + (size_t)l * 3 * DFF, args.conv_b + (size_t)l * DFF, (LAS float*)(lds + EPI_LDS), (LAS f32x2*)(lds + EPI_LDS + 8192)};
            pg8::gemm_phase<EpiGU, pg8::StaticOrder>(lds, g, S, E);
        } else if ((PHMASK & 64) && sp == 4) {
            const float* cw = args.conv_w + (size_t)l * 3 * DFF; const float* cb = args.conv_b + (size_t)l * DFF; const int st = seq / 256;
            for (int i = gtid; i < 256 * 2 * (DFF / 4); i += nthr) {
                const int grp = i % (DFF / 4), e2 = (i / (DFF / 4)) & 1, pm = i / (2 * (DFF / 4)), j = grp * 4;
                const float* Ep = EDGE + (size_t)pm * 6 * DFF + j;
                const f32x4 w0 = *(const f32x4*)(cw + j), w1 = *(const f32x4*)(cw + DFF + j), w2 = *(const f32x4*)(cw + 2 * DFF + j), cbv = *(const f32x4*)(cb + j);
                f32x4 ga, gb, gc, up; const f32x4 z = (f32x4){0.f, 0.f, 0.f, 0.f}; int row;
                if (e2 == 0) { ga = (pm % st == 0) ? z : *(const f32x4*)(Ep - 6 * DFF + 3 * DFF); gb = *(const f32x4*)(Ep); gc = *(const f32x4*)(Ep + DFF); up = *(const f32x4*)(Ep + 4 * DFF); row = pm * 256; }
                else { ga = *(const f32x4*)(Ep + 2 * DFF); gb = *(const f32x4*)(Ep + 3 * DFF); gc = (pm % st == st - 1) ? z : *(const f32x4*)(Ep + 6 * DFF); up = *(const f32x4*)(Ep + 5 * DFF); row = pm * 256 + 255; }
                const f32x4 cv = cbv + w0 * ga + w1 * gb + w2 * gc;
                u32x2 w; w.x = cvt_pk_bf16(gelu_erf(cv[0]) * up[0], gelu_erf(cv[1]) * up[1]); w.y = cvt_pk_bf16(gelu_erf(cv[2]) * up[2], gelu_erf(cv[3]) * up[3]);
                *(u32x2*)(HMID + (size_t)row * DFF + j) = w; }
        } else if (PHMASK & 128) {
            pg8::Gemm g{HMID, (const bf16_t*)(ws + WS_WDN) + (size_t)l * DM * DFF, MT, DM, DFF};
            pg8::StaticOrder S; S.init(MT, DM, G, (int)blockIdx.x);
            EpiRes E{nullptr, V, ST1, args.ln1_g + l * DM, args.ln1_b + l * DM, ST2, l == 0 ? XB : nullptr, (LAS f32x2*)(lds + EPI_LDS), (LAS f32x2*)(lds + EPI_LDS + 8192)};
            pg8::gemm_phase<EpiRes, pg8::StaticOrder>(lds, g, S, E);
        }
    }
}

extern "C" void kernel_launch(void* const* d_in, const int* in_sizes, int n_in, void* d_out, int out_size, void* d_ws, size_t ws_size, hipStream_t stream) {
    static int grid = 0;
    if (grid == 0) {
        if (n_in != 19 || ws_size < WS_END) { fprintf(stderr, "kernel_launch: unexpected n_in %d / ws %zu\n", n_in, ws_size); grid = -1; return; }
        int dev = 0, cus = 0, per_cu = 0;
        hipGetDevice(&dev); hipDeviceGetAttribute(&cus, hipDeviceAttributeMultiprocessorCount, dev);
        if (hipFuncSetAttribute((const void*)fwd, hipFuncAttributeMaxDynamicSharedMemorySize, LDS_BYTES) != hipSuccess) { fprintf(stderr, "kernel_launch: hipFuncSetAttribute failed\n"); grid = -1; return; }
        hipOccupancyMaxActiveBlocksPerMultiprocessor(&per_cu, (const void*)fwd, 512, LDS_BYTES);
        (void)hipGetLastError();
        if (per_cu < 1) per_cu = 1;
        grid = cus;
    }
    if (grid < 0) return;
    hipMemsetAsync((char*)d_ws + WS_CTL, 0, CTL_BYTES, stream);
    Args a{};
    a.xin[0] = (const float*)d_in[0]; a.xin[1] = (const float*)d_in[1]; a.w_in = (const float*)d_in[2]; a.gate_bias = (const float*)d_in[3];
    a.lam_q1 = (const float*)d_in[4]; a.lam_k1 = (const float*)d_in[5]; a.lam_q2 = (const float*)d_in[6]; a.lam_k2 = (const float*)d_in[7];
    a.att_g = (const float*)d_in[8]; a.lstm_g = (const float*)d_in[9]; a.w_out = (const float*)d_in[10]; a.ln1_g = (const float*)d_in[11]; a.ln1_b = (const float*)d_in[12];
    a.w_gu = (const float*)d_in[13]; a.conv_w = (const float*)d_in[14]; a.conv_b = (const float*)d_in[15]; a.w_down = (const float*)d_in[16]; a.ln2_g = (const float*)d_in[17]; a.ln2_b = (const float*)d_in[18];
    a.out = (float*)d_out; a.ws = (unsigned char*)d_ws;
#if MK_MULTI
    for (int ph = 0; ph < NPHASE; ++ph) { a.ph_lo = ph; a.ph_hi = ph + 1; hipLaunchKernelGGL(fwd, dim3(grid), dim3(512), LDS_BYTES, stream, a); }
#else
    a.ph_lo = 0; a.ph_hi = NPHASE;
    void* kargs[] = {&a};
    hipError_t e = hipLaunchCooperativeKernel((const void*)fwd, dim3(grid), dim3(512), kargs, LDS_BYTES, stream);
    if (e != hipSuccess) fprintf(stderr, "kernel_launch: cooperative launch failed: %s (grid %d)\n", hipGetErrorString(e), grid);
#endif
}
```

Measured before the change: 12.92 ms.

## Split bidirectional mLSTM into per-direction work items with async combine

Each mLSTM work item, which used to run the forward and backward scans one after the other, is split into two independent per-direction items. Each writes its hidden states to a new workspace buffer, and an atomic counter lets whichever direction finishes second do the combine, normalize and gate step into the mixed output. This roughly halves the serial critical path per head and doubles the available parallelism for load balancing against the attention items. The change also prefetches the next chunk's Q/K/V/gates into registers, batches the transpose LDS reads before the MFMAs, and switches to fast exp/log intrinsics. In exchange it adds extra global traffic for the intermediate hidden states and depends on the flag counters being zero at the start of each phase.

```diff
diff --git a/kernel.hip b/kernel.hip
--- a/kernel.hip
+++ b/kernel.hip
@@ -30,12 +30,13 @@
 
 constexpr size_t MiB = 1u << 20;
 constexpr size_t WS_CTL = 0, CTL_BYTES = 1 * MiB;
+constexpr size_t CTL_FLAG = 40960;
 constexpr size_t CTL_KMAX = 32768;
 constexpr size_t CTL_C1IN = 65536, CTL_C2IN = 81920, CTL_C1GU = 98304, CTL_C2GU = 147456;
 constexpr size_t WS_LAM = 1 * MiB;
 constexpr size_t WS_WIN = 2 * MiB, WS_WOUT = 15 * MiB, WS_WGU = 19 * MiB, WS_WDN = 41 * MiB;
 constexpr size_t WS_ST1 = 52 * MiB, WS_ST2 = 54 * MiB, WS_GATES = 56 * MiB, WS_EDGE = 60 * MiB;
-constexpr size_t WS_XB = 80 * MiB, WS_MIXED = 208 * MiB, WS_PROJ = 336 * MiB, WS_END = 720 * MiB;
+constexpr size_t WS_XB = 80 * MiB, WS_MIXED = 208 * MiB, WS_PROJ = 336 * MiB, WS_HDIR = 720 * MiB, WS_END = 848 * MiB;
 
 __device__ __forceinline__ unsigned cvt_pk_bf16(float lo, float hi) { unsigned r; asm volatile("v_cvt_pk_bf16_f32 %0, %1, %2" : "=v"(r) : "v"(lo), "v"(hi)); return r; }
 __device__ __forceinline__ float bf2f(bf16_t b) { return __uint_as_float(((unsigned)b) << 16); }
@@ -530,172 +531,197 @@
 constexpr int V_U = 0, V_MX = 128, V_EINT = 256, V_EEND = 384, V_EMO = 512, V_QN = 640, V_RS = 768, V_GI = 896, V_GF = 1024, V_NST = 1152, V_NPART = 1216, V_SCAL = 1728;
 constexpr int HS_PITCH = 132;
 __device__ __forceinline__ s16x4 trr(unsigned addr) { s16x4 r; asm volatile("ds_read_b64_tr_b16 %0, %1" : "=&v"(r) : "v"(addr) : "memory"); return r; }
-#define TRWAIT2(a, b) asm volatile("s_waitcnt lgkmcnt(0)" : "+v"(a), "+v"(b) :: "memory")
 #define TRWAIT4(a, b, c, d) asm volatile("s_waitcnt lgkmcnt(0)" : "+v"(a), "+v"(b), "+v"(c), "+v"(d) :: "memory")
+#define TRWAIT8(a, b, c, d, e, f, g, h) asm volatile("s_waitcnt lgkmcnt(0)" : "+v"(a), "+v"(b), "+v"(c), "+v"(d), "+v"(e), "+v"(f), "+v"(g), "+v"(h) :: "memory")
 #define CAT(L, H) (bf16x8){L[0], L[1], L[2], L[3], H[0], H[1], H[2], H[3]}
-__device__ __forceinline__ float logsig(float x) { return fminf(x, 0.f) - log1pf(expf(-fabsf(x))); }
-
-__device__ __forceinline__ void mlstm_item(const bf16_t* __restrict__ proj, const float* __restrict__ gates, bf16_t* mixed, const float* __restrict__ lstm_g,
-                                           int seq, long row0, int h, LAS unsigned char* lds) {
+__device__ __forceinline__ float logsig(float x) { return fminf(x, 0.f) - __logf(1.0f + __expf(-fabsf(x))); }
+
+__device__ __forceinline__ void mlstm_dir(const bf16_t* __restrict__ proj, const float* __restrict__ gates, bf16_t* __restrict__ hdir,
+                                          int seq, long row0, int h, int dir, LAS unsigned char* lds) {
     const int tid0 = opaque_tid();
     LAS float* vec = (LAS float*)(lds + OFF_VEC);
     const unsigned lbase = (unsigned)(uintptr_t)lds;
     const int nc = seq / 128;
     constexpr float L2E = 1.4426950408889634f;
-    for (int dir = 0; dir < 2; ++dir) {
-        f32x16 Cst = {};
-        if (tid0 < 64) vec[V_NST + tid0] = 0.f;
-        float m_state = 0.f;
+    f32x16 Cst = {};
+    if (tid0 < 64) vec[V_NST + tid0] = 0.f;
+    float m_state = 0.f;
+    bf16x8 pq[2], pk[2], pv[4]; float pgi = 0.f, pgf = 0.f;
+#define POSB(cb_, j) ((cb_) + (dir ? 127 - (j) : (j)))
+#define PREFETCH(cidx) do { const long cb_ = row0 + (long)(cidx) * 128; \
+        _Pragma("unroll") for (int i = 0; i < 2; ++i) { const int chunk = tid0 + 512 * i, j = chunk >> 3, c8 = chunk & 7; const bf16_t* src = proj + (size_t)POSB(cb_, j) * NPROJ + h * 64 + c8 * 8; \
+            pq[i] = *(const bf16x8*)(src + 1536); pk[i] = *(const bf16x8*)(src + 1792); } \
+        _Pragma("unroll") for (int i = 0; i < 4; ++i) { const int chunk = tid0 + 512 * i, j = chunk >> 4, c16 = chunk & 15; \
+            pv[i] = *(const bf16x8*)(proj + (size_t)POSB(cb_, j) * NPROJ + 2048 + h * 128 + c16 * 8); } \
+        if (tid0 < 128) { const float* gp = gates + (size_t)POSB(cb_, tid0) * 16; pgi = gp[(dir ? 8 : 0) + h]; pgf = gp[(dir ? 12 : 4) + h]; } } while (0)
+    PREFETCH(dir ? nc - 1 : 0);
+    __syncthreads();
+    for (int cc = 0; cc < nc; ++cc) {
+        int tid = tid0; asm volatile("" : "+v"(tid));
+        const int wid = tid >> 6, lane = tid & 63, r = lane & 31, hh = lane >> 5, i16 = lane & 15, q4 = i16 >> 2, p4 = i16 & 3, blk = (lane >> 4) & 1;
+        const int rb = wid >> 1, ch = wid & 1, db = wid >> 2, eb = wid & 3;
+        const int c = dir ? nc - 1 - cc : cc;
+        const long cbase = row0 + (long)c * 128;
+#pragma unroll
+        for (int i = 0; i < 2; ++i) { const int chunk = tid + 512 * i, j = chunk >> 3, c8 = chunk & 7;
+            *(LAS bf16x8*)(lds + OFF_Q + j * QP + c8 * 16) = pq[i]; *(LAS bf16x8*)(lds + OFF_K + j * QP + c8 * 16) = pk[i]; }
+#pragma unroll
+        for (int i = 0; i < 4; ++i) { const int chunk = tid + 512 * i, j = chunk >> 4, c16 = chunk & 15; *(LAS bf16x8*)(lds + OFF_V + j * VP + c16 * 16) = pv[i]; }
+        if (tid < 128) { vec[V_GI + tid] = pgi; vec[V_GF + tid] = pgf; }
+#pragma unroll
+        for (int i = 0; i < 16; ++i) *(LAS bf16_t*)(lds + OFF_C + (32 * db + crow(i, hh)) * CP + (32 * eb + r) * 2) = f2bf(Cst[i]);
         __syncthreads();
-        for (int cc = 0; cc < nc; ++cc) {
-            int tid = tid0; asm volatile("" : "+v"(tid));
-            const int wid = tid >> 6, lane = tid & 63, r = lane & 31, hh = lane >> 5, i16 = lane & 15, q4 = i16 >> 2, p4 = i16 & 3, blk = (lane >> 4) & 1;
-            const int rb = wid >> 1, ch = wid & 1, db = wid >> 2, eb = wid & 3;
-            const int c = dir ? nc - 1 - cc : cc;
-            const long cbase = row0 + (long)c * 128;
-#define POS(j) (cbase + (dir ? 127 - (j) : (j)))
-#pragma unroll
-            for (int i = 0; i < 2; ++i) { const int chunk = tid + 512 * i, j = chunk >> 3, c8 = chunk & 7; const bf16_t* src = proj + (size_t)POS(j) * NPROJ + h * 64 + c8 * 8;
-                *(LAS bf16x8*)(lds + OFF_Q + j * QP + c8 * 16) = *(const bf16x8*)(src + 1536);
-                *(LAS bf16x8*)(lds + OFF_K + j * QP + c8 * 16) = *(const bf16x8*)(src + 1792); }
-#pragma unroll
-            for (int i = 0; i < 4; ++i) { const int chunk = tid + 512 * i, j = chunk >> 4, c16 = chunk & 15;
-                *(LAS bf16x8*)(lds + OFF_V + j * VP + c16 * 16) = *(const bf16x8*)(proj + (size_t)POS(j) * NPROJ + 2048 + h * 128 + c16 * 8); }
-            if (tid < 128) { const float* gp = gates + (size_t)POS(tid) * 16; vec[V_GI + tid] = gp[(dir ? 8 : 0) + h]; vec[V_GF + tid] = gp[(dir ? 12 : 4) + h]; }
-#pragma unroll
-            for (int i = 0; i < 16; ++i) *(LAS bf16_t*)(lds + OFF_C + (32 * db + crow(i, hh)) * CP + (32 * eb + r) * 2) = f2bf(Cst[i]);
-            __syncthreads();
-            if (wid == 0) {
-                const float gf0 = vec[V_GF + 2 * lane], gf1 = vec[V_GF + 2 * lane + 1], gi0 = vec[V_GI + 2 * lane], gi1 = vec[V_GI + 2 * lane + 1];
-                const float lf0 = logsig(gf0), lf1 = logsig(gf1);
-                float incl = lf0 + lf1;
-#pragma unroll
-                for (int d = 1; d < 64; d <<= 1) { const float t = __shfl_up(incl, d); if (lane >= d) incl += t; }
-                const float b1 = incl, b0 = incl - lf1, g = __shfl(incl, 63);
-                const float u0 = gi0 - b0, u1 = gi1 - b1;
-                float cm = fmaxf(u0, u1);
-#pragma unroll
-                for (int d = 1; d < 64; d <<= 1) { const float t = __shfl_up(cm, d); if (lane >= d) cm = fmaxf(cm, t); }
-                float excl = __shfl_up(cm, 1); if (lane == 0) excl = -INFINITY;
-                const float cmx0 = fmaxf(excl, u0), cmx1 = cm, umax = __shfl(cm, 63);
-                const float mp = m_state, mx0 = fmaxf(mp, cmx0), mx1 = fmaxf(mp, cmx1);
-                vec[V_U + 2 * lane] = u0; vec[V_U + 2 * lane + 1] = u1; vec[V_MX + 2 * lane] = mx0; vec[V_MX + 2 * lane + 1] = mx1;
-                vec[V_EINT + 2 * lane] = expf(mp - mx0); vec[V_EINT + 2 * lane + 1] = expf(mp - mx1);
-                vec[V_EEND + 2 * lane] = expf(u0 - umax); vec[V_EEND + 2 * lane + 1] = expf(u1 - umax);
-                vec[V_EMO + 2 * lane] = expf(-(b0 + mx0)); vec[V_EMO + 2 * lane + 1] = expf(-(b1 + mx1));
-                const float m_loc = g + umax, m_new = fmaxf(g + mp, m_loc);
-                if (lane == 0) { vec[V_SCAL] = expf(g + mp - m_new); vec[V_SCAL + 1] = expf(m_loc - m_new); }
-                m_state = m_new;
-            }
-            bf16x8 qa[4];
-#pragma unroll
-            for (int ks = 0; ks < 4; ++ks) qa[ks] = *(const LAS bf16x8*)(lds + OFF_Q + (32 * rb + r) * QP + (16 * ks + 8 * hh) * 2);
-            f32x16 Sv[2] = {}, Ov[2] = {};
-#pragma unroll
-            for (int t = 0; t < 2; ++t) {
-                if (2 * ch + t <= rb) {
-#pragma unroll
-                    for (int ks = 0; ks < 4; ++ks) { const bf16x8 kb = *(const LAS bf16x8*)(lds + OFF_K + (64 * ch + 32 * t + r) * QP + (16 * ks + 8 * hh) * 2);
-                        Sv[t] = __builtin_amdgcn_mfma_f32_32x32x16_bf16(qa[ks], kb, Sv[t], 0, 0, 0); } }
-#pragma unroll
-                for (int ks = 0; ks < 4; ++ks) { const unsigned a0 = lbase + OFF_C + (16 * ks + 8 * hh + q4) * CP + (64 * ch + 32 * t + 16 * blk + 4 * p4) * 2;
-                    s16x4 lo = trr(a0), hi4 = trr(a0 + 4 * CP); TRWAIT2(lo, hi4);
-                    Ov[t] = __builtin_amdgcn_mfma_f32_32x32x16_bf16(qa[ks], CAT(lo, hi4), Ov[t], 0, 0, 0); }
-            }
-            { const int j = tid >> 2, part = tid & 3; float s = 0.f;
-#pragma unroll
-              for (int k2 = 0; k2 < 2; ++k2) { const bf16x8 qv = *(const LAS bf16x8*)(lds + OFF_Q + j * QP + (16 * part + 8 * k2) * 2);
-#pragma unroll
-                  for (int e = 0; e < 8; ++e) s += bf2f((bf16_t)qv[e]) * vec[V_NST + 16 * part + 8 * k2 + e]; }
-              s += __shfl_xor(s, 1); s += __shfl_xor(s, 2); if (part == 0) vec[V_QN + j] = s; }
-            __syncthreads();
-#pragma unroll
-            for (int i = 0; i < 2; ++i) { const int chunk = tid + 512 * i, j = chunk >> 3, c8 = chunk & 7; const float ee = vec[V_EEND + j];
-                const bf16x8 kv = *(const LAS bf16x8*)(lds + OFF_K + j * QP + c8 * 16); u32x4 w;
-                w.x = cvt_pk_bf16(bf2f((bf16_t)kv[0]) * ee, bf2f((bf16_t)kv[1]) * ee); w.y = cvt_pk_bf16(bf2f((bf16_t)kv[2]) * ee, bf2f((bf16_t)kv[3]) * ee);
-                w.z = cvt_pk_bf16(bf2f((bf16_t)kv[4]) * ee, bf2f((bf16_t)kv[5]) * ee); w.w = cvt_pk_bf16(bf2f((bf16_t)kv[6]) * ee, bf2f((bf16_t)kv[7]) * ee);
-                *(LAS u32x4*)(lds + OFF_KE + j * QP + c8 * 16) = w; }
-            {
-                const float us0 = vec[V_U + 64 * ch + r] * L2E, us1 = vec[V_U + 64 * ch + 32 + r] * L2E;
-#pragma unroll
-                for (int i = 0; i < 16; ++i) { const int j = 32 * rb + crow(i, hh); const float mxj = vec[V_MX + j] * L2E, ei = vec[V_EINT + j];
-                    const int s0 = 64 * ch + r, s1 = s0 + 32;
-                    Sv[0][i] = (s0 <= j) ? Sv[0][i] * __builtin_amdgcn_exp2f(us0 - mxj) : 0.f;
-                    Sv[1][i] = (s1 <= j) ? Sv[1][i] * __builtin_amdgcn_exp2f(us1 - mxj) : 0.f;
-                    Ov[0][i] *= ei; Ov[1][i] *= ei; }
-            }
-            __syncthreads();
-#pragma unroll
-            for (int t = 0; t < 2; ++t)
-#pragma unroll
-                for (int i = 0; i < 16; ++i) *(LAS bf16_t*)(lds + OFF_Q + (32 * rb + crow(i, hh)) * SP + (64 * ch + 32 * t + r) * 2) = f2bf(Sv[t][i]);
-            __syncthreads();
+        if (cc + 1 < nc) PREFETCH(dir ? nc - 2 - cc : cc + 1);
+        if (wid == 0) {
+            const float gf0 = vec[V_GF + 2 * lane], gf1 = vec[V_GF + 2 * lane + 1], gi0 = vec[V_GI + 2 * lane], gi1 = vec[V_GI + 2 * lane + 1];
+            const float lf0 = logsig(gf0), lf1 = logsig(gf1);
+            float incl = lf0 + lf1;
+#pragma unroll
+            for (int d = 1; d < 64; d <<= 1) { const float t = __shfl_up(incl, d); if (lane >= d) incl += t; }
+            const float b1 = incl, b0 = incl - lf1, g = __shfl(incl, 63);
+            const float u0 = gi0 - b0, u1 = gi1 - b1;
+            float cm = fmaxf(u0, u1);
+#pragma unroll
+            for (int d = 1; d < 64; d <<= 1) { const float t = __shfl_up(cm, d); if (lane >= d) cm = fmaxf(cm, t); }
+            float excl = __shfl_up(cm, 1); if (lane == 0) excl = -INFINITY;
+            const float cmx0 = fmaxf(excl, u0), cmx1 = cm, umax = __shfl(cm, 63);
+            const float mp = m_state, mx0 = fmaxf(mp, cmx0), mx1 = fmaxf(mp, cmx1);
+            vec[V_U + 2 * lane] = u0; vec[V_U + 2 * lane + 1] = u1; vec[V_MX + 2 * lane] = mx0; vec[V_MX + 2 * lane + 1] = mx1;
+            vec[V_EINT + 2 * lane] = __expf(mp - mx0); vec[V_EINT + 2 * lane + 1] = __expf(mp - mx1);
+            vec[V_EEND + 2 * lane] = __expf(u0 - umax); vec[V_EEND + 2 * lane + 1] = __expf(u1 - umax);
+            vec[V_EMO + 2 * lane] = __expf(-(b0 + mx0)); vec[V_EMO + 2 * lane + 1] = __expf(-(b1 + mx1));
+            const float m_loc = g + umax, m_new = fmaxf(g + mp, m_loc);
+            if (lane == 0) { vec[V_SCAL] = __expf(g + mp - m_new); vec[V_SCAL + 1] = __expf(m_loc - m_new); }
+            m_state = m_new;
+        }
+        bf16x8 qa[4];
+#pragma unroll
+        for (int ks = 0; ks < 4; ++ks) qa[ks] = *(const LAS bf16x8*)(lds + OFF_Q + (32 * rb + r) * QP + (16 * ks + 8 * hh) * 2);
+        f32x16 Sv[2] = {}, Ov[2] = {};
+#pragma unroll
+        for (int t = 0; t < 2; ++t) {
+            if (2 * ch + t <= rb) {
+#pragma unroll
+                for (int ks = 0; ks < 4; ++ks) { const bf16x8 kb = *(const LAS bf16x8*)(lds + OFF_K + (64 * ch + 32 * t + r) * QP + (16 * ks + 8 * hh) * 2);
+                    Sv[t] = __builtin_amdgcn_mfma_f32_32x32x16_bf16(qa[ks], kb, Sv[t], 0, 0, 0); } }
+        }
+#pragma unroll
+        for (int t = 0; t < 2; ++t) {
+            const unsigned a0 = lbase + OFF_C + (8 * hh + q4) * CP + (64 * ch + 32 * t + 16 * blk + 4 * p4) * 2;
+            s16x4 l0 = trr(a0), h0 = trr(a0 + 4 * CP), l1 = trr(a0 + 16 * CP), h1 = trr(a0 + 20 * CP), l2 = trr(a0 + 32 * CP), h2 = trr(a0 + 36 * CP), l3 = trr(a0 + 48 * CP), h3 = trr(a0 + 52 * CP);
+            TRWAIT8(l0, h0, l1, h1, l2, h2, l3, h3);
+            Ov[t] = __builtin_amdgcn_mfma_f32_32x32x16_bf16(qa[0], CAT(l0, h0), Ov[t], 0, 0, 0);
+            Ov[t] = __builtin_amdgcn_mfma_f32_32x32x16_bf16(qa[1], CAT(l1, h1), Ov[t], 0, 0, 0);
+            Ov[t] = __builtin_amdgcn_mfma_f32_32x32x16_bf16(qa[2], CAT(l2, h2), Ov[t], 0, 0, 0);
+            Ov[t] = __builtin_amdgcn_mfma_f32_32x32x16_bf16(qa[3], CAT(l3, h3), Ov[t], 0, 0, 0);
+        }
+        { const int j = tid >> 2, part = tid & 3; float s = 0.f;
+#pragma unroll
+          for (int k2 = 0; k2 < 2; ++k2) { const bf16x8 qv = *(const LAS bf16x8*)(lds + OFF_Q + j * QP + (16 * part + 8 * k2) * 2);
+#pragma unroll
+              for (int e = 0; e < 8; ++e) s += bf2f((bf16_t)qv[e]) * vec[V_NST + 16 * part + 8 * k2 + e]; }
+          s += __shfl_xor(s, 1); s += __shfl_xor(s, 2); if (part == 0) vec[V_QN + j] = s; }
+        __syncthreads();
+#pragma unroll
+        for (int i = 0; i < 2; ++i) { const int chunk = tid + 512 * i, j = chunk >> 3, c8 = chunk & 7; const float ee = vec[V_EEND + j];
+            const bf16x8 kv = *(const LAS bf16x8*)(lds + OFF_K + j * QP + c8 * 16); u32x4 w;
+            w.x = cvt_pk_bf16(bf2f((bf16_t)kv[0]) * ee, bf2f((bf16_t)kv[1]) * ee); w.y = cvt_pk_bf16(bf2f((bf16_t)kv[2]) * ee, bf2f((bf16_t)kv[3]) * ee);
+            w.z = cvt_pk_bf16(bf2f((bf16_t)kv[4]) * ee, bf2f((bf16_t)kv[5]) * ee); w.w = cvt_pk_bf16(bf2f((bf16_t)kv[6]) * ee, bf2f((bf16_t)kv[7]) * ee);
+            *(LAS u32x4*)(lds + OFF_KE + j * QP + c8 * 16) = w; }
+        {
+            const float us0 = vec[V_U + 64 * ch + r] * L2E, us1 = vec[V_U + 64 * ch + 32 + r] * L2E;
+#pragma unroll
+            for (int i = 0; i < 16; ++i) { const int j = 32 * rb + crow(i, hh); const float mxj = vec[V_MX + j] * L2E, ei = vec[V_EINT + j];
+                const int s0 = 64 * ch + r, s1 = s0 + 32;
+                Sv[0][i] = (s0 <= j) ? Sv[0][i] * __builtin_amdgcn_exp2f(us0 - mxj) : 0.f;
+                Sv[1][i] = (s1 <= j) ? Sv[1][i] * __builtin_amdgcn_exp2f(us1 - mxj) : 0.f;
+                Ov[0][i] *= ei; Ov[1][i] *= ei; }
+        }
+        __syncthreads();
+#pragma unroll
+        for (int t = 0; t < 2; ++t)
+#pragma unroll
+            for (int i = 0; i < 16; ++i) *(LAS bf16_t*)(lds + OFF_Q + (32 * rb + crow(i, hh)) * SP + (64 * ch + 32 * t + r) * 2) = f2bf(Sv[t][i]);
+        __syncthreads();
 #pragma unroll 1
-            for (int ks = 0; ks < 2 * (rb + 1); ++ks) {
-                const bf16x8 a = *(const LAS bf16x8*)(lds + OFF_Q + (32 * rb + r) * SP + (16 * ks + 8 * hh) * 2);
-                const unsigned a0 = lbase + OFF_V + (16 * ks + 8 * hh + q4) * VP + (64 * ch + 16 * blk + 4 * p4) * 2;
-                s16x4 l0 = trr(a0), h0 = trr(a0 + 4 * VP), l1 = trr(a0 + 64), h1 = trr(a0 + 4 * VP + 64); TRWAIT4(l0, h0, l1, h1);
-                Ov[0] = __builtin_amdgcn_mfma_f32_32x32x16_bf16(a, CAT(l0, h0), Ov[0], 0, 0, 0);
-                Ov[1] = __builtin_amdgcn_mfma_f32_32x32x16_bf16(a, CAT(l1, h1), Ov[1], 0, 0, 0);
-            }
-            { const int j = tid >> 2, part = tid & 3; float s = 0.f;
-#pragma unroll
-              for (int k4 = 0; k4 < 4; ++k4) { const bf16x8 sv = *(const LAS bf16x8*)(lds + OFF_Q + j * SP + (32 * part + 8 * k4) * 2);
-#pragma unroll
-                  for (int e = 0; e < 8; ++e) s += bf2f((bf16_t)sv[e]); }
-              s += __shfl_xor(s, 1); s += __shfl_xor(s, 2); if (part == 0) vec[V_RS + j] = s; }
-            f32x16 Cl = {};
-#pragma unroll 2
-            for (int ks = 0; ks < 8; ++ks) {
-                const unsigned aa = lbase + OFF_KE + (16 * ks + 8 * hh + q4) * QP + (32 * db + 16 * blk + 4 * p4) * 2;
-                const unsigned ab = lbase + OFF_V + (16 * ks + 8 * hh + q4) * VP + (32 * eb + 16 * blk + 4 * p4) * 2;
-                s16x4 la = trr(aa), ha = trr(aa + 4 * QP), lb = trr(ab), hb = trr(ab + 4 * VP); TRWAIT4(la, ha, lb, hb);
-                Cl = __builtin_amdgcn_mfma_f32_32x32x16_bf16(CAT(la, ha), CAT(lb, hb), Cl, 0, 0, 0);
-            }
-            const float sa = vec[V_SCAL], sb = vec[V_SCAL + 1];
-#pragma unroll
-            for (int i = 0; i < 16; ++i) Cst[i] = sa * Cst[i] + sb * Cl[i];
-            { const int d = tid & 63, part = tid >> 6; float s = 0.f;
-#pragma unroll
-              for (int k = 0; k < 16; ++k) s += bf2f(*(const LAS bf16_t*)(lds + OFF_KE + (16 * part + k) * QP + d * 2));
-              vec[V_NPART + part * 64 + d] = s; }
-            __syncthreads();
-            if (tid < 64) { float nl = 0.f;
-#pragma unroll
-                for (int p = 0; p < 8; ++p) nl += vec[V_NPART + p * 64 + tid];
-                vec[V_NST + tid] = sa * vec[V_NST + tid] + sb * nl; }
-            LAS float* HS = (LAS float*)lds;
-#pragma unroll
-            for (int i = 0; i < 16; ++i) { const int j = 32 * rb + crow(i, hh);
-                const float den = vec[V_EINT + j] * vec[V_QN + j] + vec[V_RS + j];
-                const float scl = 1.0f / fmaxf(fabsf(den), vec[V_EMO + j]);
-                bf16_t* op = mixed + (size_t)POS(j) * DM + 512 + h * 128 + 64 * ch + r;
-                if (dir == 0) { op[0] = f2bf(Ov[0][i] * scl); op[32] = f2bf(Ov[1][i] * scl); }
-                else { HS[j * HS_PITCH + 64 * ch + r] = Ov[0][i] * scl + bf2f(op[0]); HS[j * HS_PITCH + 64 * ch + 32 + r] = Ov[1][i] * scl + bf2f(op[32]); } }
-            if (dir == 1) {
-                __syncthreads();
-                const int j = tid >> 2, part = tid & 3; float ss = 0.f;
-#pragma unroll
-                for (int k = 0; k < 8; ++k) { const f32x4 x = *(const LAS f32x4*)(HS + j * HS_PITCH + 32 * part + 4 * k);
-                    ss += (x[0] * x[0] + x[1] * x[1]) + (x[2] * x[2] + x[3] * x[3]); }
-                ss += __shfl_xor(ss, 1); ss += __shfl_xor(ss, 2);
-                const float rs = rsqrtf(ss * (1.f / 128.f) + EPS);
-                const bf16_t* lop = proj + (size_t)POS(j) * NPROJ + 2560 + h * 128 + 32 * part;
-                bf16_t* op = mixed + (size_t)POS(j) * DM + 512 + h * 128 + 32 * part;
-                const float* gp = lstm_g + h * 128 + 32 * part;
-#pragma unroll
-                for (int k = 0; k < 4; ++k) { const bf16x8 lo8 = *(const bf16x8*)(lop + 8 * k); float ov[8];
-                    const f32x4 xa = *(const LAS f32x4*)(HS + j * HS_PITCH + 32 * part + 8 * k), xb4 = *(const LAS f32x4*)(HS + j * HS_PITCH + 32 * part + 8 * k + 4);
-                    const float hv8[8] = {xa[0], xa[1], xa[2], xa[3], xb4[0], xb4[1], xb4[2], xb4[3]};
-#pragma unroll
-                    for (int e = 0; e < 8; ++e) { const float lg = bf2f((bf16_t)lo8[e]); const float sg = 1.0f / (1.0f + expf(-lg)); ov[e] = sg * hv8[e] * rs * gp[8 * k + e]; }
-                    u32x4 w; w.x = cvt_pk_bf16(ov[0], ov[1]); w.y = cvt_pk_bf16(ov[2], ov[3]); w.z = cvt_pk_bf16(ov[4], ov[5]); w.w = cvt_pk_bf16(ov[6], ov[7]);
-                    *(u32x4*)(op + 8 * k) = w; }
-            }
-            __syncthreads();
-#undef POS
-        }
-        __threadfence(); __syncthreads();
+        for (int kp = 0; kp <= rb; ++kp) {
+            const bf16x8 a0v = *(const LAS bf16x8*)(lds + OFF_Q + (32 * rb + r) * SP + (32 * kp + 8 * hh) * 2), a1v = *(const LAS bf16x8*)(lds + OFF_Q + (32 * rb + r) * SP + (32 * kp + 16 + 8 * hh) * 2);
+            const unsigned a0 = lbase + OFF_V + (32 * kp + 8 * hh + q4) * VP + (64 * ch + 16 * blk + 4 * p4) * 2;
+            s16x4 l0 = trr(a0), h0 = trr(a0 + 4 * VP), l1 = trr(a0 + 64), h1 = trr(a0 + 4 * VP + 64);
+            s16x4 l2 = trr(a0 + 16 * VP), h2 = trr(a0 + 20 * VP), l3 = trr(a0 + 16 * VP + 64), h3 = trr(a0 + 20 * VP + 64);
+            TRWAIT8(l0, h0, l1, h1, l2, h2, l3, h3);
+            Ov[0] = __builtin_amdgcn_mfma_f32_32x32x16_bf16(a0v, CAT(l0, h0), Ov[0], 0, 0, 0);
+            Ov[1] = __builtin_amdgcn_mfma_f32_32x32x16_bf16(a0v, CAT(l1, h1), Ov[1], 0, 0, 0);
+            Ov[0] = __builtin_amdgcn_mfma_f32_32x32x16_bf16(a1v, CAT(l2, h2), Ov[0], 0, 0, 0);
+            Ov[1] = __builtin_amdgcn_mfma_f32_32x32x16_bf16(a1v, CAT(l3, h3), Ov[1], 0, 0, 0);
+        }
+        { const int j = tid >> 2, part = tid & 3; float s = 0.f;
+#pragma unroll
+          for (int k4 = 0; k4 < 4; ++k4) { const bf16x8 sv = *(const LAS bf16x8*)(lds + OFF_Q + j * SP + (32 * part + 8 * k4) * 2);
+#pragma unroll
+              for (int e = 0; e < 8; ++e) s += bf2f((bf16_t)sv[e]); }
+          s += __shfl_xor(s, 1); s += __shfl_xor(s, 2); if (part == 0) vec[V_RS + j] = s; }
+        f32x16 Cl = {};
+#pragma unroll 1
+        for (int kp = 0; kp < 4; ++kp) {
+            const unsigned aa = lbase + OFF_KE + (32 * kp + 8 * hh + q4) * QP + (32 * db + 16 * blk + 4 * p4) * 2;
+            const unsigned ab = lbase + OFF_V + (32 * kp + 8 * hh + q4) * VP + (32 * eb + 16 * blk + 4 * p4) * 2;
+            s16x4 la = trr(aa), ha = trr(aa + 4 * QP), lb = trr(ab), hb = trr(ab + 4 * VP), la2 = trr(aa + 16 * QP), ha2 = trr(aa + 20 * QP), lb2 = trr(ab + 16 * VP), hb2 = trr(ab + 20 * VP);
+            TRWAIT8(la, ha, lb, hb, la2, ha2, lb2, hb2);
+            Cl = __builtin_amdgcn_mfma_f32_32x32x16_bf16(CAT(la, ha), CAT(lb, hb), Cl, 0, 0, 0);
+            Cl = __builtin_amdgcn_mfma_f32_32x32x16_bf16(CAT(la2, ha2), CAT(lb2, hb2), Cl, 0, 0, 0);
+        }
+        const float sa = vec[V_SCAL], sb = vec[V_SCAL + 1];
+#pragma unroll
+        for (int i = 0; i < 16; ++i) Cst[i] = sa * Cst[i] + sb * Cl[i];
+        { const int d = tid & 63, part = tid >> 6; float s = 0.f;
+#pragma unroll
+          for (int k = 0; k < 16; ++k) s += bf2f(*(const LAS bf16_t*)(lds + OFF_KE + (16 * part + k) * QP + d * 2));
+          vec[V_NPART + part * 64 + d] = s; }
+        __syncthreads();
+        if (tid < 64) { float nl = 0.f;
+#pragma unroll
+            for (int p = 0; p < 8; ++p) nl += vec[V_NPART + p * 64 + tid];
+            vec[V_NST + tid] = sa * vec[V_NST + tid] + sb * nl; }
+        LAS float* HS = (LAS float*)lds;
+#pragma unroll
+        for (int i = 0; i < 16; ++i) { const int j = 32 * rb + crow(i, hh);
+            const float den = vec[V_EINT + j] * vec[V_QN + j] + vec[V_RS + j];
+            const float scl = 1.0f / fmaxf(fabsf(den), vec[V_EMO + j]);
+            HS[j * HS_PITCH + 64 * ch + r] = Ov[0][i] * scl; HS[j * HS_PITCH + 64 * ch + 32 + r] = Ov[1][i] * scl; }
+        __syncthreads();
+        { const int j = tid >> 2, part = tid & 3;
+          bf16_t* op = hdir + (size_t)POSB(cbase, j) * 512 + h * 128 + 32 * part;
+#pragma unroll
+          for (int k = 0; k < 4; ++k) { const f32x4 xa = *(const LAS f32x4*)(HS + j * HS_PITCH + 32 * part + 8 * k), xb4 = *(const LAS f32x4*)(HS + j * HS_PITCH + 32 * part + 8 * k + 4);
+              u32x4 w; w.x = cvt_pk_bf16(xa[0], xa[1]); w.y = cvt_pk_bf16(xa[2], xa[3]); w.z = cvt_pk_bf16(xb4[0], xb4[1]); w.w = cvt_pk_bf16(xb4[2], xb4[3]);
+              *(u32x4*)(op + 8 * k) = w; } }
+        __syncthreads();
+    }
+#undef POSB
+#undef PREFETCH
+}
+
+__device__ __forceinline__ void mlstm_combine(const bf16_t* __restrict__ proj, const bf16_t* hf, const bf16_t* hb, bf16_t* __restrict__ mixed, const float* __restrict__ lstm_g, int seq, long row0, int h) {
+    const int tid = opaque_tid(), part = tid & 3;
+    const float* gp = lstm_g + h * 128 + 32 * part;
+    for (int r0 = 0; r0 < seq; r0 += 128) {
+        const size_t row = (size_t)(row0 + r0 + (tid >> 2));
+        const bf16_t* fp = hf + row * 512 + h * 128 + 32 * part; const bf16_t* bp = hb + row * 512 + h * 128 + 32 * part;
+        const bf16_t* lop = proj + row * NPROJ + 2560 + h * 128 + 32 * part; bf16_t* op = mixed + row * DM + 512 + h * 128 + 32 * part;
+        float hs[32]; float ss = 0.f;
+#pragma unroll
+        for (int k = 0; k < 4; ++k) { const bf16x8 a = *(const bf16x8*)(fp + 8 * k), b = *(const bf16x8*)(bp + 8 * k);
+#pragma unroll
+            for (int e = 0; e < 8; ++e) { const float x = bf2f((bf16_t)a[e]) + bf2f((bf16_t)b[e]); hs[8 * k + e] = x; ss += x * x; } }
+        ss += __shfl_xor(ss, 1); ss += __shfl_xor(ss, 2);
+        const float rs = rsqrtf(ss * (1.f / 128.f) + EPS);
+#pragma unroll
+        for (int k = 0; k < 4; ++k) { const bf16x8 lo8 = *(const bf16x8*)(lop + 8 * k); float ov[8];
+#pragma unroll
+            for (int e = 0; e < 8; ++e) { const float lg = bf2f((bf16_t)lo8[e]); const float sg = 1.0f / (1.0f + __expf(-lg)); ov[e] = sg * hs[8 * k + e] * rs * gp[8 * k + e]; }
+            u32x4 w; w.x = cvt_pk_bf16(ov[0], ov[1]); w.y = cvt_pk_bf16(ov[2], ov[3]); w.z = cvt_pk_bf16(ov[4], ov[5]); w.w = cvt_pk_bf16(ov[6], ov[7]);
+            *(u32x4*)(op + 8 * k) = w; }
     }
 }
 }
@@ -808,7 +834,9 @@
         } else if ((PHMASK & 12) && sp == 1) {
             unsigned* qc = QCNT + (size_t)((trunk * 2 + l) * 8) * 64;
             const int myx = (int)(__builtin_amdgcn_s_getreg((3 << 11) | 20) & 7);
-            const int npair = nseq / 2, nqb = seq / 128, nitems = npair * (1 + nqb);
+            const int npair = nseq / 2, nqb = seq / 128, nitems = npair * (2 + nqb);
+            unsigned* FLAG = (unsigned*)(ws + CTL_FLAG) + (trunk * 2 + l) * 128;
+            bf16_t* HDIR = (bf16_t*)(ws + WS_HDIR);
             const float lam = LAMV[l]; const float lam_init = 0.8f - 0.6f * expf(-0.3f * (float)l);
             LAS int* sitem = (LAS int*)(lds + LDS_BYTES - 64);
             for (int qq = 0; qq < 8; ++qq) {
@@ -820,11 +848,18 @@
                     __syncthreads();
                     if (item >= nitems) break;
                     const int nbh = nseq / 8;
-                    if ((PHMASK & 4) && item < npair) {
-                        const int h = 3 - item / nbh, b = ((x - 2 * h) & 7) + 8 * (item % nbh);
-                        ml::mlstm_item(PROJ, GATES, MIXED, args.lstm_g + l * 512, seq, (long)b * seq, h, lds);
+                    if ((PHMASK & 4) && item < 2 * npair) {
+                        const int pi = item >> 1, dir = item & 1, h = 3 - pi / nbh, b = ((x - 2 * h) & 7) + 8 * (pi % nbh);
+                        ml::mlstm_dir(PROJ, GATES, HDIR + (size_t)dir * MT * 512, seq, (long)b * seq, h, dir, lds);
+                        __threadfence();
+                        __syncthreads();
+                        if (tid == 0) sitem[1] = (int)atomicAdd(FLAG + b * 4 + h, 1u);
+                        __syncthreads();
+                        const int old = sitem[1];
+                        if (old == 1) { __threadfence(); ml::mlstm_combine(PROJ, HDIR, HDIR + (size_t)MT * 512, MIXED, args.lstm_g + l * 512, seq, (long)b * seq, h); }
+                        __syncthreads();
                     } else if (PHMASK & 8) {
-                        const int a = item - npair, pi = a / nqb, qb = a % nqb, h = 3 - pi / nbh, b = ((x - 2 * h) & 7) + 8 * (pi % nbh);
+                        const int a = item - 2 * npair, pi = a / nqb, qb = a % nqb, h = 3 - pi / nbh, b = ((x - 2 * h) & 7) + 8 * (pi % nbh);
                         const float slope = exp2f(-2.0f * (float)(h + 1));
                         att::attn_unit(PROJ, MIXED, args.att_g + l * 512, seq, (long)b * seq, h, qb, lam, -slope, 1.0f - lam_init, __uint_as_float(KMAX[b * 4 + h]), (LAS char*)lds);
                     }
```

Measured after the change: 12.40 ms. 1.04x faster.
